# Kernel optimization log

Hardware: AMD Instinct MI355X
Metric: run time of the kernel (lower is better)

The kernel has to match this reference:

```python
"""Hybrid streaming encoder trunk: one inference step for two request groups that share weights.

Per layer (DEPTH layers):
  h = RMSNorm(x) * (1 + scale1(c)) + shift1(c)
  z = h @ w_in + b_in, one combined projection whose columns are split between the mLSTM branch,
      the HGRN2 branch and the two per-channel merge gates
  mLSTM branch (8 heads x 256): causal depthwise conv (width 4) + SiLU on q/k columns, exponential
      input gate, sigmoid forget gate, running-max stabiliser, chunkwise-parallel matrix memory,
      per-head RMSNorm, sigmoid output gate, projection to D_MODEL
  HGRN2 branch (16 heads, key/forget dim 128, value dim 128): forget gate with layer-wise lower bound,
      key = 1 - forget, chunkwise gated linear recurrence, per-head RMSNorm, sigmoid output gate,
      projection to D_MODEL
  merged = sigmoid(gA) * branchA + sigmoid(gB) * branchB ; x += gate1(c) * (merged @ w_o)
  h = RMSNorm(x) * (1 + scale2(c)) + shift2(c) ; x += gate2(c) * (relu(h @ w_up)^2 @ w_down)
Final RMSNorm.

All recurrences are exact per-frame causal recurrences; chunks of CHUNK frames are only a blocking
device, so a frame reads itself and earlier frames (which is within the chunk-causal reach).

Inputs:
  x_prompt (BATCH, SEQ, D_MODEL)          first SEQ frames of BATCH new streams (positions 0..SEQ-1)
  x_sample (DEC_BATCH, DEC_SEQ, D_MODEL)  next frames of DEC_BATCH running streams (positions PAST_LEN..)
  cache_conv    (DEPTH, DEC_BATCH, CONV_W-1, 2*MA_WIDTH)   last pre-conv mLSTM q/k rows
  state_mlstm_C (DEPTH, DEC_BATCH, MA_HEADS, MA_HEAD_DIM, MA_HEAD_DIM)  stabilised matrix memory
  state_mlstm_n (DEPTH, DEC_BATCH, MA_HEADS, MA_HEAD_DIM)  stabilised normaliser
  state_mlstm_m (DEPTH, DEC_BATCH, MA_HEADS)               running-max stabiliser
  state_hgrn    (DEPTH, DEC_BATCH, HB_HEADS, HB_KEY_DIM, HB_VAL_DIM)  HGRN2 expanded state
  c_prompt (BATCH, D_MODEL), c_sample (DEC_BATCH, D_MODEL)  conditioning vectors
  weights with leading DEPTH axis (final_g is (D_MODEL,))
Returns the tuple
  (y_prompt (BATCH, SEQ, D_MODEL), y_sample (DEC_BATCH, DEC_SEQ, D_MODEL),
   conv_p (DEPTH, BATCH, CONV_W-1, 2*MA_WIDTH), C_p (DEPTH, BATCH, MA_HEADS, MA_HEAD_DIM, MA_HEAD_DIM),
   n_p (DEPTH, BATCH, MA_HEADS, MA_HEAD_DIM), m_p (DEPTH, BATCH, MA_HEADS),
   S_p (DEPTH, BATCH, HB_HEADS, HB_KEY_DIM, HB_VAL_DIM),
   conv_s, C_s, n_s, m_s, S_s  (same layouts with DEC_BATCH))
"""
import jax, jax.numpy as jnp
from jax import lax
import numpy as np

D_MODEL = 2048
BATCH = 4
SEQ = 4096
DEPTH = 4
DEC_BATCH = 8
DEC_SEQ = 16

CHUNK = 64
MA_HEADS = 8
MA_HEAD_DIM = 256
MA_WIDTH = MA_HEADS * MA_HEAD_DIM
CONV_W = 4
HB_HEADS = 16
HB_KEY_DIM = 128
HB_VAL_DIM = 128
HB_WIDTH = HB_HEADS * HB_KEY_DIM
HB_VWIDTH = HB_HEADS * HB_VAL_DIM
D_FF = 4 * D_MODEL
N_IN = 4 * MA_WIDTH + 2 * HB_WIDTH + 2 * HB_VWIDTH + 2 * D_MODEL + 2 * MA_HEADS
EPS = 1e-6
NEG = -1e30


def rmsnorm(x, g):
    xf = x.astype(jnp.float32)
    y = xf * lax.rsqrt(jnp.mean(xf * xf, axis=-1, keepdims=True) + EPS)
    return (y * g.astype(jnp.float32)).astype(x.dtype)


def head_rmsnorm(h, g):
    y = h * lax.rsqrt(jnp.mean(h * h, axis=-1, keepdims=True) + EPS)
    return y.reshape(h.shape[:2] + (-1,)) * g.astype(jnp.float32)


def to_chunks(a, L):
    B, T = a.shape[:2]
    return jnp.swapaxes(a.reshape((B, T // L, L) + a.shape[2:]), 0, 1)


def from_chunks(a):
    a = jnp.swapaxes(a, 0, 1)
    return a.reshape((a.shape[0], a.shape[1] * a.shape[2]) + a.shape[3:])


def causal_dwconv(buf, u, w, b):
    full = jnp.concatenate([buf.astype(jnp.float32), u], axis=1)
    T = u.shape[1]
    wf = w.astype(jnp.float32)
    y = b.astype(jnp.float32) + full[:, 0:T] * wf[0]
    for j in range(1, CONV_W):
        y = y + full[:, j:j + T] * wf[j]
    return y, full[:, -(CONV_W - 1):]


def mlstm_step(carry, inp):
    c_mat, n_vec, m_run = carry
    q, k, v, ig, lf = inp
    L = q.shape[1]
    mask = jnp.tril(jnp.ones((L, L), dtype=bool))
    b = jnp.swapaxes(jnp.cumsum(lf, axis=1), 1, 2)
    igt = jnp.swapaxes(ig, 1, 2)
    log_d = jnp.where(mask, b[..., :, None] - b[..., None, :] + igt[..., None, :], NEG)
    log_inter = b + m_run[..., None]
    m_t = jnp.maximum(log_inter, jnp.max(log_d, axis=-1))
    d = jnp.exp(log_d - m_t[..., None])
    w_inter = jnp.exp(log_inter - m_t)
    s = jnp.einsum('blhd,bshd->bhls', q, k) * d
    num = (jnp.einsum('bhls,bshv->blhv', s, v)
           + jnp.swapaxes(w_inter, 1, 2)[..., None] * jnp.einsum('blhd,bhdv->blhv', q, c_mat))
    qn = jnp.sum(s, axis=-1) + w_inter * jnp.einsum('blhd,bhd->bhl', q, n_vec)
    denom = jnp.maximum(jnp.abs(qn), jnp.exp(-m_t))
    h = num / jnp.swapaxes(denom, 1, 2)[..., None]
    w_last = jnp.swapaxes(d[..., -1, :], 1, 2)[..., None]
    decay = w_inter[..., -1]
    c_new = decay[..., None, None] * c_mat + jnp.einsum('bshd,bshv->bhdv', k * w_last, v)
    n_new = decay[..., None] * n_vec + jnp.sum(k * w_last, axis=1)
    return (c_new, n_new, m_t[..., -1]), h


def mlstm_scan(q, k, v, ig, lf, c0, n0, m0):
    L = min(CHUNK, q.shape[1])
    xs = (to_chunks(q, L), to_chunks(k, L), to_chunks(v, L), to_chunks(ig, L), to_chunks(lf, L))
    init = (c0.astype(jnp.float32), n0.astype(jnp.float32), m0.astype(jnp.float32))
    (c1, n1, m1), h = lax.scan(mlstm_step, init, xs)
    return from_chunks(h), c1, n1, m1


def hgrn_step(s_mat, inp):
    q, k, v, lf = inp
    L = q.shape[1]
    mask = jnp.tril(jnp.ones((L, L), dtype=bool))[:, :, None, None]
    b = jnp.cumsum(lf, axis=1)
    decay = jnp.exp(jnp.where(mask, b[:, :, None] - b[:, None, :], NEG))
    a = jnp.einsum('btshd,bshd->bhts', decay * q[:, :, None], k)
    o = jnp.einsum('bhts,bshv->bthv', a, v) + jnp.einsum('bthd,bhdv->bthv', q * jnp.exp(b), s_mat)
    b_last = b[:, -1]
    s_new = (jnp.exp(b_last)[..., None] * s_mat
             + jnp.einsum('bshd,bshv->bhdv', k * jnp.exp(b_last[:, None] - b), v))
    return s_new, o


def hgrn_scan(q, k, v, lf, s0):
    L = min(CHUNK, q.shape[1])
    xs = (to_chunks(q, L), to_chunks(k, L), to_chunks(v, L), to_chunks(lf, L))
    s1, o = lax.scan(hgrn_step, s0.astype(jnp.float32), xs)
    return from_chunks(o), s1


def mixer_block(h, conv_buf, c0, n0, m0, s0, lb, w_in, b_in, conv_w, conv_b,
                ma_norm, hb_norm, w_br_a, w_br_b, w_o):
    B, T, _ = h.shape
    dt = h.dtype
    z = (h @ w_in + b_in).astype(jnp.float32)
    cuts = [int(i) for i in np.cumsum([2 * MA_WIDTH, MA_WIDTH, MA_WIDTH, HB_WIDTH, HB_WIDTH,
                                      HB_VWIDTH, HB_VWIDTH, D_MODEL, D_MODEL, MA_HEADS])]
    qk_a, v_a, o_a, q_b, f_b, i_b, og_b, g_a, g_b, ig_a, fg_a = jnp.split(z, cuts, axis=-1)
    qk_a, new_buf = causal_dwconv(conv_buf, qk_a, conv_w, conv_b)
    q_a, k_a = jnp.split(jax.nn.silu(qk_a), 2, axis=-1)
    q_a = q_a.reshape(B, T, MA_HEADS, MA_HEAD_DIM)
    k_a = k_a.reshape(B, T, MA_HEADS, MA_HEAD_DIM) * (MA_HEAD_DIM ** -0.5)
    v_a = v_a.reshape(B, T, MA_HEADS, MA_HEAD_DIM)
    h_a, c1, n1, m1 = mlstm_scan(q_a, k_a, v_a, ig_a, jax.nn.log_sigmoid(fg_a), c0, n0, m0)
    y_a = head_rmsnorm(h_a, ma_norm) * jax.nn.sigmoid(o_a)
    lb = lb.astype(jnp.float32)
    f_gate = lb + (1.0 - lb) * jax.nn.sigmoid(f_b)
    log_f = jnp.log(f_gate)
    k_b = (1.0 - lb) * jax.nn.sigmoid(-f_b)
    q_b = jax.nn.silu(q_b)
    hshape = (B, T, HB_HEADS, HB_KEY_DIM)
    h_b, s1 = hgrn_scan(q_b.reshape(hshape), k_b.reshape(hshape),
                        i_b.reshape(B, T, HB_HEADS, HB_VAL_DIM), log_f.reshape(hshape), s0)
    y_b = head_rmsnorm(h_b, hb_norm) * jax.nn.sigmoid(og_b)
    merged = (jax.nn.sigmoid(g_a) * (y_a.astype(dt) @ w_br_a)
              + jax.nn.sigmoid(g_b) * (y_b.astype(dt) @ w_br_b))
    out = merged.astype(dt) @ w_o
    return out, new_buf, c1, n1, m1, s1


def trunk(x, c, conv_c, st_c, st_n, st_m, st_s, lb_all, ada_w, ada_b, norm1_g, norm2_g,
          w_in, b_in, conv_w, conv_b, ma_norm, hb_norm, w_br_a, w_br_b, w_o, w_up, w_down, final_g):
    cs = jax.nn.silu(c)
    bufs, cms, nvs, mrs, sms = [], [], [], [], []
    for l in range(DEPTH):
        mod = (cs @ ada_w[l] + ada_b[l])[:, None, :]
        sh1, sc1, g1, sh2, sc2, g2 = jnp.split(mod, 6, axis=-1)
        h = rmsnorm(x, norm1_g[l]) * (1 + sc1) + sh1
        out, buf, c1, n1, m1, s1 = mixer_block(h, conv_c[l], st_c[l], st_n[l], st_m[l], st_s[l], lb_all[l],
                                               w_in[l], b_in[l], conv_w[l], conv_b[l], ma_norm[l], hb_norm[l],
                                               w_br_a[l], w_br_b[l], w_o[l])
        x = x + (g1 * out).astype(x.dtype)
        h = rmsnorm(x, norm2_g[l]) * (1 + sc2) + sh2
        u = jnp.square(jax.nn.relu(h @ w_up[l]))
        x = x + (g2 * (u @ w_down[l])).astype(x.dtype)
        bufs.append(buf); cms.append(c1); nvs.append(n1); mrs.append(m1); sms.append(s1)
    y = rmsnorm(x, final_g)
    return y, jnp.stack(bufs), jnp.stack(cms), jnp.stack(nvs), jnp.stack(mrs), jnp.stack(sms)


def setup_inputs(seed: int = 0) -> dict:
    key = jax.random.key(seed)
    ks = jax.random.split(key, 32)
    f32 = jnp.float32

    def nrm(k, shape, s):
        return jax.random.normal(k, shape, f32) * s

    D = D_MODEL
    b_in = nrm(ks[13], (DEPTH, N_IN), 0.02)
    fg_off = jax.random.uniform(ks[14], (DEPTH, MA_HEADS), f32, minval=3.0, maxval=6.0)
    b_in = b_in.at[:, N_IN - MA_HEADS:].add(fg_off)
    return {
        'x_prompt': nrm(ks[0], (BATCH, SEQ, D), 1.0),
        'x_sample': nrm(ks[1], (DEC_BATCH, DEC_SEQ, D), 1.0),
        'cache_conv': nrm(ks[2], (DEPTH, DEC_BATCH, CONV_W - 1, 2 * MA_WIDTH), 1.0),
        'state_mlstm_C': nrm(ks[3], (DEPTH, DEC_BATCH, MA_HEADS, MA_HEAD_DIM, MA_HEAD_DIM), 0.1),
        'state_mlstm_n': nrm(ks[4], (DEPTH, DEC_BATCH, MA_HEADS, MA_HEAD_DIM), 0.1),
        'state_mlstm_m': nrm(ks[5], (DEPTH, DEC_BATCH, MA_HEADS), 1.0),
        'state_hgrn': nrm(ks[6], (DEPTH, DEC_BATCH, HB_HEADS, HB_KEY_DIM, HB_VAL_DIM), 0.3),
        'c_prompt': nrm(ks[7], (BATCH, D), 1.0),
        'c_sample': nrm(ks[8], (DEC_BATCH, D), 1.0),
        'ada_w': nrm(ks[9], (DEPTH, D, 6 * D), 0.5 * D ** -0.5),
        'ada_b': nrm(ks[10], (DEPTH, 6 * D), 0.02),
        'norm1_g': 1.0 + nrm(ks[11], (DEPTH, D), 0.02),
        'norm2_g': 1.0 + nrm(ks[12], (DEPTH, D), 0.02),
        'w_in': nrm(ks[15], (DEPTH, D, N_IN), D ** -0.5),
        'b_in': b_in,
        'conv_w': nrm(ks[16], (DEPTH, CONV_W, 2 * MA_WIDTH), 0.5),
        'conv_b': nrm(ks[17], (DEPTH, 2 * MA_WIDTH), 0.02),
        'ma_norm': 1.0 + nrm(ks[18], (DEPTH, MA_WIDTH), 0.02),
        'hgrn_lb_raw': nrm(ks[19], (DEPTH, HB_WIDTH), 1.0),
        'hb_norm': 1.0 + nrm(ks[20], (DEPTH, HB_VWIDTH), 0.02),
        'w_br_a': nrm(ks[21], (DEPTH, MA_WIDTH, D), MA_WIDTH ** -0.5),
        'w_br_b': nrm(ks[22], (DEPTH, HB_VWIDTH, D), HB_VWIDTH ** -0.5),
        'w_o': nrm(ks[23], (DEPTH, D, D), D ** -0.5),
        'w_up': nrm(ks[24], (DEPTH, D, D_FF), D ** -0.5),
        'w_down': nrm(ks[25], (DEPTH, D_FF, D), D_FF ** -0.5),
        'final_g': 1.0 + nrm(ks[26], (D,), 0.02),
    }


def reference(x_prompt, x_sample, cache_conv, state_mlstm_C, state_mlstm_n, state_mlstm_m, state_hgrn,
              c_prompt, c_sample, ada_w, ada_b, norm1_g, norm2_g, w_in, b_in, conv_w, conv_b, ma_norm,
              hgrn_lb_raw, hb_norm, w_br_a, w_br_b, w_o, w_up, w_down, final_g):
    lb_sm = jax.nn.softmax(hgrn_lb_raw.astype(jnp.float32), axis=0)
    lb_all = jnp.cumsum(lb_sm, axis=0) - lb_sm[0]
    weights = (ada_w, ada_b, norm1_g, norm2_g, w_in, b_in, conv_w, conv_b, ma_norm, hb_norm,
               w_br_a, w_br_b, w_o, w_up, w_down, final_g)
    bp = x_prompt.shape[0]
    f32 = jnp.float32
    z_conv = jnp.zeros((DEPTH, bp, CONV_W - 1, 2 * MA_WIDTH), f32)
    z_c = jnp.zeros((DEPTH, bp, MA_HEADS, MA_HEAD_DIM, MA_HEAD_DIM), f32)
    z_n = jnp.zeros((DEPTH, bp, MA_HEADS, MA_HEAD_DIM), f32)
    z_m = jnp.zeros((DEPTH, bp, MA_HEADS), f32)
    z_s = jnp.zeros((DEPTH, bp, HB_HEADS, HB_KEY_DIM, HB_VAL_DIM), f32)
    y_prompt, conv_p, c_p, n_p, m_p, s_p = trunk(x_prompt, c_prompt, z_conv, z_c, z_n, z_m, z_s,
                                                 lb_all, *weights)
    y_sample, conv_s, c_s, n_s, m_s, s_s = trunk(x_sample, c_sample, cache_conv, state_mlstm_C,
                                                 state_mlstm_n, state_mlstm_m, state_hgrn,
                                                 lb_all, *weights)
    return (y_prompt, y_sample, conv_p, c_p, n_p, m_p, s_p, conv_s, c_s, n_s, m_s, s_s)
```

## Files before the change

### kernel.hip

```cpp
#include <hip/hip_runtime.h>
#include <cstdio>
#include <cstdint>
#ifndef MK_PER_PHASE
#define MK_PER_PHASE 0
#endif
namespace pg8 {
#define PG8_LAS __attribute__((address_space(3)))
typedef unsigned short bf16_t;
typedef short bf16x8 __attribute__((ext_vector_type(8)));
typedef float f32x4 __attribute__((ext_vector_type(4)));
typedef unsigned u32x4 __attribute__((ext_vector_type(4)));
constexpr int BM = 256, BK = 64, HALF = 128, HTB = HALF * BK * 2  , STAGE_BYTES = 8 * HTB, NXCD = 8, WGM = 8;

__host__ __device__ __forceinline__ int lds_byte(int r, int c) { const int st = (r >> 4) * 2 + (c >> 5), rr = r & 15, cc = c & 31, ob = rr * 64 + cc * 2; return st * 1024 + (ob ^ (((ob >> 9) & 1) << 5)); }
__host__ __device__ __forceinline__ void stage_rc(int b, int& R, int& C) { const int st = b / 1024, sb = b % 1024, swz = sb ^ (((sb >> 9) & 1) << 5); R = (st >> 1) * 16 + swz / 64; C = (st & 1) * 32 + (swz % 64) / 2; }
__host__ __device__ __forceinline__ int perm32(int rho) { const int n = rho >> 4, i = rho & 15; return 8 * (i >> 2) + 4 * n + (i & 3); }

struct Unit { int pm, pn; };
struct Gemm { const bf16_t* A; const bf16_t* Bt; int M, N, K; };

struct StaticOrder {
    int nM, nN, nwg, G, c;
    __host__ __device__ void init(int M, int N, int G_, int c_) { nM = M / BM; nN = N / BM; nwg = nM * nN; G = G_; c = c_; }
    __host__ __device__ bool next(int i, Unit& u) const {
        const long L = (long)i * G + c; if (L >= nwg) return false;
        int wgid = (int)L; { const int q = nwg / NXCD, r = nwg % NXCD, xcd = wgid % NXCD, off = wgid / NXCD; wgid = (xcd < r ? xcd * (q + 1) : r * (q + 1) + (xcd - r) * q) + off; }
        const int nig = WGM * nN, gid = wgid / nig, fm = gid * WGM, gsz = (nM - fm) < WGM ? (nM - fm) : WGM;
        u.pm = fm + ((wgid % nig) % gsz); u.pn = (wgid % nig) / gsz; return true;
    }
    __device__ __forceinline__ void a_ready(const Unit&) const {}
    __device__ __forceinline__ void done(const Unit&) const {}
};

__device__ __forceinline__ unsigned cvt_pk_bf16(float lo, float hi) { unsigned r; asm volatile("v_cvt_pk_bf16_f32 %0, %1, %2" : "=v"(r) : "v"(lo), "v"(hi)); return r; }
typedef float f32x2 __attribute__((ext_vector_type(2)));
template <class Epi, class Sched, bool ALIGN_EPI = false, bool SP2 = false>
__device__ __forceinline__ void gemm_phase(PG8_LAS unsigned char* lds, const Gemm g, const Sched& S, const Epi& E) {
    int tid_ = threadIdx.x; asm volatile("" : "+v"(tid_));
    const int tid = tid_, wid = __builtin_amdgcn_readfirstlane(tid >> 6), lane = tid & 63, wr = wid >> 2, wc = wid & 3, fr = lane & 15, fq = lane >> 4;
    const int K = g.K, nt = K / BK;
    unsigned voffA[2], voffB[2];
#pragma unroll
    for (int i = 0; i < 2; ++i) { int R, C; stage_rc(tid * 16 + i * 8192, R, C); const int Rb = Epi::PERM ? ((R & ~31) + perm32(R & 31)) : R;
        voffA[i] = (unsigned)(R * K + C) * 2u; voffB[i] = (unsigned)(Rb * K + C) * 2u; }
    const size_t kstep = (size_t)(BK * 2);
    const size_t hstep = (size_t)HALF * K * 2;
    const size_t tstep = 2 * hstep;
    const unsigned ldsw = (unsigned)wid * 1024u;
    const int aoff = lds_byte(wr * 64 + fr, fq * 8), boff = lds_byte(wc * 32 + fr, fq * 8);
#define PG8_SA(b, h) (((b) * 2 + (h)) * HTB)
#define PG8_SB(b, h) ((4 + (b) * 2 + (h)) * HTB)
#define PG8_STAGE(bufoff, gbase, voff) do { _Pragma("unroll") for (int _i = 0; _i < 2; ++_i) \
        __builtin_amdgcn_global_load_lds((const unsigned*)((const char*)(gbase) + (voff)[_i]), (PG8_LAS unsigned*)(lds + (bufoff) + ldsw + _i * 8192), 16, 0, 0); } while (0)
#define PG8_LDA(dst, b, h) do { _Pragma("unroll") for (int m = 0; m < 4; ++m) _Pragma("unroll") for (int k = 0; k < 2; ++k) dst[m][k] = *(const PG8_LAS bf16x8*)(lds + PG8_SA(b, h) + aoff + m * 2048 + k * 1024); } while (0)
#define PG8_LDB(dst, b, h) do { _Pragma("unroll") for (int n = 0; n < 2; ++n) _Pragma("unroll") for (int k = 0; k < 2; ++k) dst[n][k] = *(const PG8_LAS bf16x8*)(lds + PG8_SB(b, h) + boff + n * 2048 + k * 1024); } while (0)
#define PG8_MMA(ai, bj, At, Bt) do { __builtin_amdgcn_s_setprio(1); _Pragma("unroll") for (int m = 0; m < 4; ++m) _Pragma("unroll") for (int n = 0; n < 2; ++n) _Pragma("unroll") for (int k = 0; k < 2; ++k) \
        acc[ai][bj][m][n] = __builtin_amdgcn_mfma_f32_16x16x32_bf16(Bt[n][k], At[m][k], acc[ai][bj][m][n], 0, 0, 0); __builtin_amdgcn_s_setprio(0); } while (0)
#define PG8_WAIT_V(n) asm volatile("s_waitcnt vmcnt(" #n ")" ::: "memory")
#define PG8_WAIT_L(n) asm volatile("s_waitcnt lgkmcnt(" #n ")" ::: "memory")
#define PG8_BAR __builtin_amdgcn_s_barrier()
#define PG8_SCHED __builtin_amdgcn_sched_barrier(0)
    Unit cur, nxt; int ui = 0;
    if (!S.next(0, cur)) return;
    f32x4 acc[2][2][4][2];
#pragma unroll
    for (int a = 0; a < 2; ++a)
#pragma unroll
        for (int b = 0; b < 2; ++b)
#pragma unroll
            for (int m = 0; m < 4; ++m)
#pragma unroll
                for (int n = 0; n < 2; ++n) acc[a][b][m][n] = (f32x4){0.f, 0.f, 0.f, 0.f};
    bf16x8 At[4][2], B0[2][2], B1[2][2];
    const char* cA = (const char*)g.A + (size_t)cur.pm * tstep; const char* cB = (const char*)g.Bt + (size_t)cur.pn * tstep;
    S.a_ready(cur);
    if constexpr (SP2) {
        PG8_STAGE(PG8_SB(0, 0), cB, voffB); PG8_STAGE(PG8_SB(0, 1), cB + hstep, voffB); PG8_STAGE(PG8_SA(0, 0), cA, voffA); PG8_STAGE(PG8_SA(0, 1), cA + hstep, voffA);
        if (wr == 1) PG8_BAR;
        PG8_WAIT_V(2); PG8_BAR;
        PG8_STAGE(PG8_SB(1, 0), cB + kstep, voffB); PG8_STAGE(PG8_SA(1, 0), cA + kstep, voffA); PG8_STAGE(PG8_SB(1, 1), cB + hstep + kstep, voffB);
        PG8_WAIT_V(6); PG8_BAR;
    } else {
        PG8_STAGE(PG8_SB(0, 0), cB, voffB); PG8_STAGE(PG8_SA(0, 0), cA, voffA); PG8_STAGE(PG8_SB(0, 1), cB + hstep, voffB); PG8_STAGE(PG8_SA(0, 1), cA + hstep, voffA);
        if (wr == 1) PG8_BAR;
        PG8_WAIT_V(4); PG8_BAR;
        PG8_STAGE(PG8_SB(1, 0), cB + kstep, voffB); PG8_STAGE(PG8_SA(1, 0), cA + kstep, voffA); PG8_STAGE(PG8_SB(1, 1), cB + hstep + kstep, voffB);
        PG8_WAIT_V(6); PG8_BAR;
    }
    for (;;) {
        const bool has_next = S.next(ui + 1, nxt);
        const char* nA = has_next ? (const char*)g.A + (size_t)nxt.pm * tstep : cA; const char* nB = has_next ? (const char*)g.Bt + (size_t)nxt.pn * tstep : cB;
        for (int t = 0; t < nt; t += 2) {
            const bool last = (t == nt - 2);
            const char* a1 = cA + (size_t)(t + 1) * kstep;
            const char* a2 = last ? nA : cA + (size_t)(t + 2) * kstep; const char* b2 = last ? nB : cB + (size_t)(t + 2) * kstep;
            const char* a3 = a2 + kstep; const char* b3 = b2 + kstep;
            if (last && has_next) S.a_ready(nxt);
            if constexpr (SP2) {
            PG8_LDB(B0, 0, 0); PG8_LDB(B1, 0, 1); PG8_SCHED; PG8_LDA(At, 0, 0); PG8_STAGE(PG8_SA(1, 1), a1 + hstep, voffA);
            PG8_WAIT_V(8); PG8_WAIT_L(0); PG8_BAR; PG8_MMA(0, 0, At, B0); PG8_MMA(0, 1, At, B1); PG8_BAR; PG8_SCHED;
            PG8_LDA(At, 0, 1); PG8_STAGE(PG8_SB(0, 0), b2, voffB); PG8_STAGE(PG8_SB(0, 1), b2 + hstep, voffB); PG8_STAGE(PG8_SA(0, 0), a2, voffA);
            PG8_WAIT_V(8); PG8_WAIT_L(0); PG8_BAR; PG8_MMA(1, 0, At, B0); PG8_MMA(1, 1, At, B1); PG8_BAR; PG8_SCHED;
            PG8_LDB(B0, 1, 0); PG8_LDB(B1, 1, 1); PG8_SCHED; PG8_LDA(At, 1, 0); PG8_STAGE(PG8_SA(0, 1), a2 + hstep, voffA);
            PG8_WAIT_V(8); PG8_WAIT_L(0); PG8_BAR; PG8_MMA(0, 0, At, B0); PG8_MMA(0, 1, At, B1); PG8_BAR; PG8_SCHED;
            PG8_LDA(At, 1, 1); PG8_STAGE(PG8_SB(1, 0), b3, voffB); PG8_STAGE(PG8_SB(1, 1), b3 + hstep, voffB); PG8_STAGE(PG8_SA(1, 0), a3, voffA);
            PG8_WAIT_V(8); PG8_WAIT_L(0); PG8_BAR; PG8_MMA(1, 0, At, B0); PG8_MMA(1, 1, At, B1); PG8_BAR; PG8_SCHED;
            } else {
            PG8_LDB(B0, 0, 0); PG8_SCHED; PG8_LDA(At, 0, 0); PG8_STAGE(PG8_SA(1, 1), a1 + hstep, voffA);
            PG8_WAIT_L(8); PG8_BAR; PG8_WAIT_L(0); PG8_MMA(0, 0, At, B0); PG8_BAR; PG8_SCHED;
            PG8_LDB(B1, 0, 1); PG8_STAGE(PG8_SB(0, 0), b2, voffB);
            PG8_BAR; PG8_WAIT_L(0); PG8_MMA(0, 1, At, B1); PG8_BAR;
            PG8_LDA(At, 0, 1); PG8_STAGE(PG8_SA(0, 0), a2, voffA);
            PG8_BAR; PG8_WAIT_L(0); PG8_MMA(1, 0, At, B0); PG8_BAR; PG8_SCHED;
            PG8_STAGE(PG8_SB(0, 1), b2 + hstep, voffB);
            PG8_WAIT_V(6); PG8_BAR; PG8_MMA(1, 1, At, B1); PG8_BAR;
            PG8_LDB(B0, 1, 0); PG8_SCHED; PG8_LDA(At, 1, 0); PG8_STAGE(PG8_SA(0, 1), a2 + hstep, voffA);
            PG8_WAIT_L(8); PG8_BAR; PG8_WAIT_L(0); PG8_MMA(0, 0, At, B0); PG8_BAR; PG8_SCHED;
            PG8_LDB(B1, 1, 1); PG8_STAGE(PG8_SB(1, 0), b3, voffB);
            PG8_BAR; PG8_WAIT_L(0); PG8_MMA(0, 1, At, B1); PG8_BAR;
            PG8_LDA(At, 1, 1); PG8_STAGE(PG8_SA(1, 0), a3, voffA);
            PG8_BAR; PG8_WAIT_L(0); PG8_MMA(1, 0, At, B0); PG8_BAR; PG8_SCHED;
            PG8_STAGE(PG8_SB(1, 1), b3 + hstep, voffB);
            PG8_WAIT_V(6); PG8_BAR; PG8_MMA(1, 1, At, B1); PG8_BAR;
            }
        }
        if constexpr (ALIGN_EPI) { if (wr == 0) PG8_BAR; }
        if constexpr (!Epi::AFTER_DRAIN) { E(acc, cur, wr, wc, fr, fq); S.done(cur); }
        if (!has_next) break;
#pragma unroll
        for (int a = 0; a < 2; ++a)
#pragma unroll
            for (int b = 0; b < 2; ++b)
#pragma unroll
                for (int m = 0; m < 4; ++m)
#pragma unroll
                    for (int n = 0; n < 2; ++n) acc[a][b][m][n] = (f32x4){0.f, 0.f, 0.f, 0.f};
        cur = nxt; cA = nA; cB = nB; ++ui;
        if constexpr (ALIGN_EPI) { if (wr == 1) PG8_BAR; }
    }
    PG8_WAIT_V(0);
    if constexpr (!ALIGN_EPI) { if (wr == 0) PG8_BAR; }
    PG8_BAR;
    if constexpr (Epi::AFTER_DRAIN) { E.fused(acc, cur, wr, wc, fr, fq, lds, wid, lane); S.done(cur); }
#undef PG8_SA
#undef PG8_SB
#undef PG8_STAGE
#undef PG8_LDA
#undef PG8_LDB
#undef PG8_MMA
#undef PG8_WAIT_V
#undef PG8_WAIT_L
#undef PG8_BAR
#undef PG8_SCHED
}
}

constexpr int D = 2048, NB = 4, SEQ = 4096, DEPTH = 4, NSB = 8, SSEQ = 16;
constexpr int MPR = NB * SEQ;
constexpr int MS = NSB * SSEQ;
constexpr int M = MPR + MS;
constexpr int MP = 16640;
constexpr int NIN = 20496, NINP = 20736;
constexpr int DFF = 8192;
constexpr int ZQK = 0, ZVA = 4096, ZOA = 6144, ZQB = 8192, ZFB = 10240, ZIB = 12288, ZOGB = 14336, ZGA = 16384, ZGB = 18432, ZGT = 20480;
constexpr int MODW = 6 * D;
constexpr float EPS = 1e-6f;
constexpr int NCHUNKS = NB * (SEQ / 64) + NSB;

__device__ __forceinline__ int row_batch(int r) { int b = r < MPR ? (r >> 12) : 4 + ((r - MPR) >> 4); return b > 11 ? 11 : b; }
__device__ __forceinline__ float bf2f(unsigned short b) { return __uint_as_float(((unsigned)b) << 16); }
__device__ __forceinline__ float sigm(float x) { return 1.0f / (1.0f + __expf(-x)); }

namespace pg8 {
__device__ __forceinline__ void unpack8(const u32x4 w, float (&f)[8]) {
    f[0] = __uint_as_float(w.x << 16); f[1] = __uint_as_float(w.x & 0xffff0000u); f[2] = __uint_as_float(w.y << 16); f[3] = __uint_as_float(w.y & 0xffff0000u);
    f[4] = __uint_as_float(w.z << 16); f[5] = __uint_as_float(w.z & 0xffff0000u); f[6] = __uint_as_float(w.w << 16); f[7] = __uint_as_float(w.w & 0xffff0000u);
}
struct EpiZ {
    static constexpr bool PERM = true, AFTER_DRAIN = false;
    bf16_t* Z; const float* bias; float* G;
    __device__ __forceinline__ void operator()(const f32x4 (&acc)[2][2][4][2], const Unit& u, int wr, int wc, int fr, int fq) const {
        const int row0 = u.pm * BM + wr * 64 + fr, col0 = u.pn * BM + wc * 32 + 8 * fq;
        f32x4 bv[2][2];
#pragma unroll
        for (int bj = 0; bj < 2; ++bj)
#pragma unroll
            for (int n = 0; n < 2; ++n) bv[bj][n] = *(const f32x4*)(bias + col0 + bj * HALF + 4 * n);
        const bool gates = (u.pn == 80) && (wc == 0) && (fq < 2);
#pragma unroll
        for (int ai = 0; ai < 2; ++ai)
#pragma unroll
            for (int m = 0; m < 4; ++m) { const int row = row0 + ai * HALF + m * 16; bf16_t* rowp = Z + (size_t)row * NINP + col0;
#pragma unroll
                for (int bj = 0; bj < 2; ++bj) { const f32x4 v0 = acc[ai][bj][m][0] + bv[bj][0], v1 = acc[ai][bj][m][1] + bv[bj][1];
                    u32x4 w; w.x = cvt_pk_bf16(v0[0], v0[1]); w.y = cvt_pk_bf16(v0[2], v0[3]); w.z = cvt_pk_bf16(v1[0], v1[1]); w.w = cvt_pk_bf16(v1[2], v1[3]);
                    *(u32x4*)(rowp + bj * HALF) = w;
                    if (bj == 0 && gates) { float* gp = G + (size_t)row * 16 + 8 * fq; *(f32x4*)gp = v0; *(f32x4*)(gp + 4) = v1; } } }
    }
};
struct EpiGateTmp {
    static constexpr bool PERM = true, AFTER_DRAIN = false;
    const bf16_t* Zg; float* T;
    __device__ __forceinline__ void operator()(const f32x4 (&acc)[2][2][4][2], const Unit& u, int wr, int wc, int fr, int fq) const {
        const int row0 = u.pm * BM + wr * 64 + fr, col0 = u.pn * BM + wc * 32 + 8 * fq;
#pragma unroll
        for (int ai = 0; ai < 2; ++ai)
#pragma unroll
            for (int m = 0; m < 4; ++m) { const int row = row0 + ai * HALF + m * 16;
#pragma unroll
                for (int bj = 0; bj < 2; ++bj) { const int c = col0 + bj * HALF; float gz[8]; unpack8(*(const u32x4*)(Zg + (size_t)row * NINP + c), gz);
                    f32x4 v0 = acc[ai][bj][m][0], v1 = acc[ai][bj][m][1];
#pragma unroll
                    for (int j = 0; j < 4; ++j) { v0[j] *= sigm(gz[j]); v1[j] *= sigm(gz[4 + j]); }
                    float* tp = T + (size_t)row * D + c; *(f32x4*)tp = v0; *(f32x4*)(tp + 4) = v1; } }
    }
};
struct EpiMerge {
    static constexpr bool PERM = true, AFTER_DRAIN = false;
    const bf16_t* Zg; const float* T; bf16_t* O;
    __device__ __forceinline__ void operator()(const f32x4 (&acc)[2][2][4][2], const Unit& u, int wr, int wc, int fr, int fq) const {
        const int row0 = u.pm * BM + wr * 64 + fr, col0 = u.pn * BM + wc * 32 + 8 * fq;
#pragma unroll
        for (int ai = 0; ai < 2; ++ai)
#pragma unroll
            for (int m = 0; m < 4; ++m) { const int row = row0 + ai * HALF + m * 16;
#pragma unroll
                for (int bj = 0; bj < 2; ++bj) { const int c = col0 + bj * HALF; float gz[8]; unpack8(*(const u32x4*)(Zg + (size_t)row * NINP + c), gz);
                    const float* tp = T + (size_t)row * D + c; f32x4 v0 = *(const f32x4*)tp, v1 = *(const f32x4*)(tp + 4);
#pragma unroll
                    for (int j = 0; j < 4; ++j) { v0[j] += acc[ai][bj][m][0][j] * sigm(gz[j]); v1[j] += acc[ai][bj][m][1][j] * sigm(gz[4 + j]); }
                    u32x4 w; w.x = cvt_pk_bf16(v0[0], v0[1]); w.y = cvt_pk_bf16(v0[2], v0[3]); w.z = cvt_pk_bf16(v1[0], v1[1]); w.w = cvt_pk_bf16(v1[2], v1[3]);
                    *(u32x4*)(O + (size_t)row * D + c) = w; } }
    }
};
struct EpiResid {
    static constexpr bool PERM = false, AFTER_DRAIN = false;
    float* X; const float* gate;
    __device__ __forceinline__ void operator()(const f32x4 (&acc)[2][2][4][2], const Unit& u, int wr, int wc, int fr, int fq) const {
        const int row0 = u.pm * BM + wr * 64 + fr, col0 = u.pn * BM + wc * 32 + 4 * fq;
#pragma unroll
        for (int ai = 0; ai < 2; ++ai)
#pragma unroll
            for (int m = 0; m < 4; ++m) { const int row = row0 + ai * HALF + m * 16; const float* gp = gate + (size_t)row_batch(row) * MODW + col0; float* xp = X + (size_t)row * D + col0;
#pragma unroll
                for (int bj = 0; bj < 2; ++bj)
#pragma unroll
                    for (int n = 0; n < 2; ++n) { const int o = bj * HALF + n * 16; const f32x4 gv = *(const f32x4*)(gp + o), xv = *(const f32x4*)(xp + o); *(f32x4*)(xp + o) = xv + gv * acc[ai][bj][m][n]; }
                asm volatile("" ::: "memory"); }
    }
};
struct EpiRelu2 {
    static constexpr bool PERM = true, AFTER_DRAIN = false;
    bf16_t* O; int ldc;
    __device__ __forceinline__ void operator()(const f32x4 (&acc)[2][2][4][2], const Unit& u, int wr, int wc, int fr, int fq) const {
        const int row0 = u.pm * BM + wr * 64 + fr, col0 = u.pn * BM + wc * 32 + 8 * fq;
#pragma unroll
        for (int ai = 0; ai < 2; ++ai)
#pragma unroll
            for (int m = 0; m < 4; ++m) { bf16_t* rowp = O + (size_t)(row0 + ai * HALF + m * 16) * ldc + col0;
#pragma unroll
                for (int bj = 0; bj < 2; ++bj) { f32x4 v0 = acc[ai][bj][m][0], v1 = acc[ai][bj][m][1];
#pragma unroll
                    for (int j = 0; j < 4; ++j) { const float a = fmaxf(v0[j], 0.f), b = fmaxf(v1[j], 0.f); v0[j] = a * a; v1[j] = b * b; }
                    u32x4 w; w.x = cvt_pk_bf16(v0[0], v0[1]); w.y = cvt_pk_bf16(v0[2], v0[3]); w.z = cvt_pk_bf16(v1[0], v1[1]); w.w = cvt_pk_bf16(v1[2], v1[3]);
                    *(u32x4*)(rowp + bj * HALF) = w; } }
    }
};
}

constexpr size_t MiB = 1u << 20;
constexpr size_t WS_CTL = 0, CTL_ZERO_BYTES = 1 * MiB;
constexpr size_t WS_MOD = 1 * MiB;
constexpr size_t WS_LB = 4 * MiB;
constexpr size_t WS_BIN = 4 * MiB + 65536;
constexpr size_t WS_E1 = 5 * MiB, WS_E2 = 8 * MiB;
constexpr size_t WS_G = 11 * MiB;
constexpr size_t WS_W = 16 * MiB;
constexpr size_t W_WIN = 0, W_WBA = 81 * MiB, W_WBB = 89 * MiB, W_WO = 97 * MiB, W_WUP = 105 * MiB, W_WDN = 137 * MiB, W_LAYER = 169 * MiB;
constexpr size_t WS_X = 692 * MiB;
constexpr size_t WS_H = 822 * MiB;
constexpr size_t WS_Z = 887 * MiB;
constexpr size_t WS_QA = 1546 * MiB;
constexpr size_t WS_KA = 1611 * MiB;
constexpr size_t WS_QB = 1676 * MiB;
constexpr size_t WS_KB = 1741 * MiB;
constexpr size_t WS_HA = 1806 * MiB;
constexpr size_t WS_HB = 1936 * MiB;
constexpr size_t WS_END = 2066 * MiB;
static_assert((size_t)NINP * D * 2 <= 81 * MiB && (size_t)MP * NINP * 2 <= (WS_QA - WS_Z) && (size_t)MP * D * 2 == 65 * MiB && WS_W + 4 * W_LAYER <= WS_X, "ws map");
constexpr int CW_BAR = 4096;

constexpr size_t O_YP = 0, O_YS = O_YP + (size_t)MPR * D, O_CONVP = O_YS + (size_t)MS * D, O_CP = O_CONVP + (size_t)DEPTH * NB * 3 * 4096,
    O_NP = O_CP + (size_t)DEPTH * NB * 8 * 65536, O_MP = O_NP + (size_t)DEPTH * NB * 8 * 256, O_SP = O_MP + (size_t)DEPTH * NB * 8,
    O_CONVS = O_SP + (size_t)DEPTH * NB * 16 * 16384, O_CS = O_CONVS + (size_t)DEPTH * NSB * 3 * 4096, O_NS = O_CS + (size_t)DEPTH * NSB * 8 * 65536,
    O_MS = O_NS + (size_t)DEPTH * NSB * 8 * 256, O_SS = O_MS + (size_t)DEPTH * NSB * 8, O_END = O_SS + (size_t)DEPTH * NSB * 16 * 16384;

constexpr int RING_OFF = 0, RING_BYTES = 131072;
constexpr int LDS_BYTES = 147456;
constexpr int MISC_OFF = LDS_BYTES - 256;
constexpr int SC_Q = 0, SC_K = 33792, SC_VT = 67584, SC_VW = 79104, SC_CT = 90624, SC_P = 132864, SC_END = 142080;
constexpr int LQB = 528;
constexpr int LVB = 144;
constexpr int HS_Q = 0, HS_K = 17408, HS_VT = 34816, HS_ST = 44032, HS_P = 61440;
constexpr int LHB = 272;
static_assert(SC_END <= MISC_OFF, "LDS map");

#define GAS __attribute__((address_space(1)))
#define LAS __attribute__((address_space(3)))
#define DI __device__ __forceinline__
typedef unsigned short bf16;
typedef float f32x4 __attribute__((ext_vector_type(4)));
typedef unsigned u32x2 __attribute__((ext_vector_type(2)));
typedef unsigned u32x4 __attribute__((ext_vector_type(4)));
typedef short bf16x8 __attribute__((ext_vector_type(8)));
typedef GAS unsigned gu32;
#define RLX_AGENT __ATOMIC_RELAXED, __HIP_MEMORY_SCOPE_AGENT
#define LDS_WAIT() asm volatile("s_waitcnt lgkmcnt(0)" ::: "memory")
#define VM_WAIT() asm volatile("s_waitcnt vmcnt(0)" ::: "memory")
DI unsigned f2bf(float f) { unsigned u = __float_as_uint(f); return (u + 0x7fffu + ((u >> 16) & 1u)) >> 16; }
DI unsigned pk2(float lo, float hi) { return f2bf(lo) | (f2bf(hi) << 16); }
DI float wave_sum(float v) {
#pragma unroll
    for (int o = 1; o < 64; o <<= 1) v += __shfl_xor(v, o);
    return v;
}
DI float logsig(float x) { return fminf(x, 0.f) - __logf(1.0f + __expf(-fabsf(x))); }
#define XB_TMO      128
#define XB_XCNT(j)  (256  + 64 * (j))
#define XB_XSUB(j)  (1280 + 64 * (j))
#define XB_XGEN(j)  (2304 + 64 * (j))
#define XB_TOP      3328
#define XB_TOPGEN   3392
#define XCD_BAR_WORDS 3456
#define XB_SPIN_CAP (1u << 18)

__device__ __forceinline__ unsigned xb_ld(unsigned* p)              { return __hip_atomic_load(p, __ATOMIC_RELAXED, __HIP_MEMORY_SCOPE_AGENT); }
__device__ __forceinline__ unsigned xb_add(unsigned* p, unsigned v) { return __hip_atomic_fetch_add(p, v, __ATOMIC_RELAXED, __HIP_MEMORY_SCOPE_AGENT); }
__device__ __forceinline__ unsigned xb_xcc_id() { return (unsigned)__builtin_amdgcn_s_getreg((3 << 11) | 20) & 0xFu; }
#define XB_SPIN(cond, bar) do { unsigned _sp = 0; while (cond) { __builtin_amdgcn_s_sleep(1); \
    if ((++_sp & 255u) == 0u) { if (xb_ld(&(bar)[XB_TMO])) break; if (_sp > XB_SPIN_CAP) { atomicAdd(&(bar)[XB_TMO], 1u); break; } } } } while (0)

struct XcdBarrier {
    unsigned* bar; unsigned x;
    volatile LAS unsigned* st;
};

__device__ __forceinline__ XcdBarrier xcd_barrier_post(unsigned* bar, volatile LAS unsigned* st) {
    XcdBarrier b; b.bar = bar; b.x = xb_xcc_id(); b.st = st;
    if (threadIdx.x == 0) (void)xb_add(&bar[XB_XCNT(b.x)], 1u);
    return b;
}
__device__ __forceinline__ void xcd_barrier_complete(unsigned* bar, unsigned x, unsigned& nloc, unsigned& nx) {
    const unsigned G = gridDim.x * gridDim.y * gridDim.z;
    unsigned sum, cnt, mine, sp = 0u;
    for (;;) {
        sum = 0u; cnt = 0u; mine = 0u;
#pragma unroll
        for (unsigned j = 0; j < 16; ++j) { const unsigned c = xb_ld(&bar[XB_XCNT(j)]); sum += c; cnt += (c > 0u) ? 1u : 0u; mine = (j == x) ? c : mine; }
        if (sum == G) break;
        __builtin_amdgcn_s_sleep(1);
        if ((++sp & 255u) == 0u) { if (xb_ld(&bar[XB_TMO])) break; if (sp > XB_SPIN_CAP) { atomicAdd(&bar[XB_TMO], 1u); break; } }
    }
    nloc = mine > 0u ? mine : 1u; nx = cnt > 0u ? cnt : 1u;
}

__device__ __forceinline__ void xcd_barrier(const XcdBarrier& b) {
    asm volatile("s_waitcnt vmcnt(0)" ::: "memory");
    __syncthreads();
    if (threadIdx.x == 0) {
        unsigned* bar = b.bar;
        __builtin_amdgcn_s_waitcnt(0);
        unsigned nloc = b.st[0], nx = b.st[1];
        if (nloc == 0u) { xcd_barrier_complete(bar, b.x, nloc, nx); b.st[0] = nloc; b.st[1] = nx; }
        const unsigned old = xb_add(&bar[XB_XSUB(b.x)], 1u);
        const unsigned gen = old / nloc;
        if (old + 1u == (gen + 1u) * nloc) {
            __builtin_amdgcn_fence(__ATOMIC_RELEASE, "agent");
            asm volatile("s_waitcnt vmcnt(0)" ::: "memory");
            const unsigned og = xb_add(&bar[XB_TOP], 1u);
            const unsigned tg = og / nx;
            if (og + 1u == (tg + 1u) * nx) xb_add(&bar[XB_TOPGEN], 1u);
            else XB_SPIN(xb_ld(&bar[XB_TOPGEN]) == tg, bar);
            __builtin_amdgcn_fence(__ATOMIC_ACQUIRE, "agent");
            xb_add(&bar[XB_XGEN(b.x)], 1u);
            asm volatile("s_waitcnt vmcnt(0)" ::: "memory");
        } else {
            XB_SPIN(xb_ld(&bar[XB_XGEN(b.x)]) == gen, bar);
            __builtin_amdgcn_fence(__ATOMIC_ACQUIRE, "agent");
            asm volatile("s_waitcnt vmcnt(0)" ::: "memory");
        }
    }
    __syncthreads();
}

struct Ctx { LAS unsigned char* lds; unsigned char* ws; const float* const* in; float* out; int tid, lane, wave, G, bid; };

DI void p0_transpose_item(const float* W, int K, int Nsrc, int Npad, bf16* WT, LAS float* scr, int item, int lane) {
    const int nblk = Npad / 32, kb = item / nblk, nb = item % nblk, k0 = 64 * kb, n0 = 32 * nb;
    const int n = n0 + (lane & 31); const bool ok = n < Nsrc;
#pragma unroll 8
    for (int i = 0; i < 32; ++i) { const int kk = 2 * i + (lane >> 5); scr[kk * 33 + (lane & 31)] = ok ? W[(size_t)(k0 + kk) * Nsrc + n] : 0.f; }
    LDS_WAIT(); asm volatile("" ::: "memory");
    const int c = lane & 7;
#pragma unroll
    for (int j = 0; j < 4; ++j) { const int nn = (lane >> 3) + 8 * j; const LAS float* s = scr + (8 * c) * 33 + nn;
        u32x4 o; o.x = pk2(s[0 * 33], s[1 * 33]); o.y = pk2(s[2 * 33], s[3 * 33]); o.z = pk2(s[4 * 33], s[5 * 33]); o.w = pk2(s[6 * 33], s[7 * 33]);
        *(GAS u32x4*)(WT + (size_t)(n0 + nn) * K + k0 + 8 * c) = o; }
    LDS_WAIT(); asm volatile("" ::: "memory");
}

DI void p0_prologue(const Ctx& F) {
    const float* const* in = F.in;
    const int gw = F.bid * 8 + F.wave, NGW = F.G * 8;
    const int gt = F.bid * 512 + F.tid, NGT = F.G * 512;
    {
        LAS float* scr = (LAS float*)(F.lds + F.wave * 16384);
        constexpr int I0 = 32 * (NINP / 32), I1 = 32 * 64, I4 = 32 * 256, I5 = 128 * 64, IL = I0 + 3 * I1 + I4 + I5;
        for (int it = gw; it < DEPTH * IL; it += NGW) {
            const int l = it / IL; int r = it % IL;
            unsigned char* wl = F.ws + WS_W + (size_t)l * W_LAYER;
            if (r < I0) { p0_transpose_item(in[13] + (size_t)l * D * NIN, D, NIN, NINP, (bf16*)(wl + W_WIN), scr, r, F.lane); continue; } r -= I0;
            if (r < I1) { p0_transpose_item(in[20] + (size_t)l * D * D, D, D, D, (bf16*)(wl + W_WBA), scr, r, F.lane); continue; } r -= I1;
            if (r < I1) { p0_transpose_item(in[21] + (size_t)l * D * D, D, D, D, (bf16*)(wl + W_WBB), scr, r, F.lane); continue; } r -= I1;
            if (r < I1) { p0_transpose_item(in[22] + (size_t)l * D * D, D, D, D, (bf16*)(wl + W_WO), scr, r, F.lane); continue; } r -= I1;
            if (r < I4) { p0_transpose_item(in[23] + (size_t)l * D * DFF, D, DFF, DFF, (bf16*)(wl + W_WUP), scr, r, F.lane); continue; } r -= I4;
            p0_transpose_item(in[24] + (size_t)l * DFF * D, DFF, D, D, (bf16*)(wl + W_WDN), scr, r, F.lane);
        }
    }
    __syncthreads();
    {
        LAS float* csT = (LAS float*)F.lds;
        LAS float* red = (LAS float*)(F.lds + 98304);
        for (int i = F.tid; i < 12 * D; i += 512) { const int r = i / D, k = i % D; const float c = r < 4 ? in[7][r * D + k] : in[8][(r - 4) * D + k]; csT[k * 12 + r] = c * sigm(c); }
        __syncthreads();
        float* MOD = (float*)(F.ws + WS_MOD);
        for (int u = F.bid; u < DEPTH * (MODW / 64); u += F.G) {
            const int l = u / (MODW / 64), j = (u % (MODW / 64)) * 64 + F.lane;
            const float* wp = in[9] + (size_t)l * D * MODW + (size_t)(256 * F.wave) * MODW + j;
            float acc[12];
#pragma unroll
            for (int r = 0; r < 12; ++r) acc[r] = 0.f;
#pragma unroll 8
            for (int k = 0; k < 256; ++k) { const float w = wp[(size_t)k * MODW]; const LAS f32x4* cp = (const LAS f32x4*)(csT + (256 * F.wave + k) * 12);
                const f32x4 c0 = cp[0], c1 = cp[1], c2 = cp[2];
                acc[0] += c0[0] * w; acc[1] += c0[1] * w; acc[2] += c0[2] * w; acc[3] += c0[3] * w; acc[4] += c1[0] * w; acc[5] += c1[1] * w; acc[6] += c1[2] * w; acc[7] += c1[3] * w;
                acc[8] += c2[0] * w; acc[9] += c2[1] * w; acc[10] += c2[2] * w; acc[11] += c2[3] * w; }
#pragma unroll
            for (int r = 0; r < 12; ++r) red[(F.wave * 12 + r) * 64 + F.lane] = acc[r];
            __syncthreads();
            for (int i = F.tid; i < 12 * 64; i += 512) { const int r = i / 64, c = i % 64; float s = 0.f;
#pragma unroll
                for (int w = 0; w < 8; ++w) s += red[(w * 12 + r) * 64 + c];
                const int jj = (u % (MODW / 64)) * 64 + c; MOD[((size_t)l * 12 + r) * MODW + jj] = s + in[10][(size_t)l * MODW + jj]; }
            __syncthreads();
        }
    }
    {
        f32x4* X4 = (f32x4*)(F.ws + WS_X); const f32x4* xp = (const f32x4*)in[0]; const f32x4* xs = (const f32x4*)in[1];
        const size_t n_p = (size_t)MPR * D / 4, n_s = (size_t)MS * D / 4, n_all = (size_t)MP * D / 4;
        for (size_t i = gt; i < n_all; i += NGT) X4[i] = i < n_p ? xp[i] : (i < n_p + n_s ? xs[i - n_p] : (f32x4){0.f, 0.f, 0.f, 0.f});
        const size_t pad0 = (size_t)M * D * 2 / 16, pad1 = (size_t)MP * D * 2 / 16;
        u32x4* h4 = (u32x4*)(F.ws + WS_H); u32x4* a4 = (u32x4*)(F.ws + WS_QA); u32x4* b4 = (u32x4*)(F.ws + WS_KA);
        for (size_t i = pad0 + gt; i < pad1; i += NGT) { const u32x4 z = {0u, 0u, 0u, 0u}; h4[i] = z; a4[i] = z; b4[i] = z; }
    }
    {
        float* LB = (float*)(F.ws + WS_LB);
        for (int d = gt; d < 2048; d += NGT) { float r[4], mx = -1e30f;
#pragma unroll
            for (int l = 0; l < 4; ++l) { r[l] = in[18][l * 2048 + d]; mx = fmaxf(mx, r[l]); }
            float e[4], s = 0.f;
#pragma unroll
            for (int l = 0; l < 4; ++l) { e[l] = __expf(r[l] - mx); s += e[l]; }
            const float inv = 1.0f / s; float cum = 0.f;
#pragma unroll
            for (int l = 0; l < 4; ++l) { if (l > 0) cum += e[l] * inv; LB[l * 2048 + d] = cum; } }
        float* BIN = (float*)(F.ws + WS_BIN);
        for (int i = gt; i < DEPTH * NINP; i += NGT) { const int l = i / NINP, c = i % NINP; BIN[i] = c < NIN ? in[14][(size_t)l * NIN + c] : 0.f; }
    }
}

DI void norm_phase(const Ctx& F, const float* gain, const float* modl  , int sh_off, int sc_off) {
    const int gw = F.bid * 8 + F.wave, NGW = F.G * 8;
    const float* X = (const float*)(F.ws + WS_X); bf16* H = (bf16*)(F.ws + WS_H);
    for (int row = gw; row < M; row += NGW) {
        const GAS f32x4* xr = (const GAS f32x4*)(X + (size_t)row * D) + F.lane;
        f32x4 v[8]; float ss = 0.f;
#pragma unroll
        for (int j = 0; j < 8; ++j) { v[j] = xr[64 * j]; ss += (v[j].x * v[j].x + v[j].y * v[j].y) + (v[j].z * v[j].z + v[j].w * v[j].w); }
        const float rs = rsqrtf(wave_sum(ss) * (1.0f / D) + EPS);
        const float* mb = modl + (size_t)row_batch(row) * MODW;
        GAS u32x2* o8 = (GAS u32x2*)(H + (size_t)row * D) + F.lane;
#pragma unroll
        for (int j = 0; j < 8; ++j) { const int c = 4 * F.lane + 256 * j; const f32x4 g = *(const f32x4*)(gain + c), sc = *(const f32x4*)(mb + sc_off + c), sh = *(const f32x4*)(mb + sh_off + c);
            const f32x4 y = (v[j] * rs) * g * (sc + 1.0f) + sh; u32x2 w; w.x = pk2(y.x, y.y); w.y = pk2(y.z, y.w); o8[64 * j] = w; }
    }
}
DI void final_norm_phase(const Ctx& F) {
    const int gw = F.bid * 8 + F.wave, NGW = F.G * 8;
    const float* X = (const float*)(F.ws + WS_X); const float* gain = F.in[25];
    for (int row = gw; row < M; row += NGW) {
        const GAS f32x4* xr = (const GAS f32x4*)(X + (size_t)row * D) + F.lane;
        f32x4 v[8]; float ss = 0.f;
#pragma unroll
        for (int j = 0; j < 8; ++j) { v[j] = xr[64 * j]; ss += (v[j].x * v[j].x + v[j].y * v[j].y) + (v[j].z * v[j].z + v[j].w * v[j].w); }
        const float rs = rsqrtf(wave_sum(ss) * (1.0f / D) + EPS);
        GAS f32x4* o = (GAS f32x4*)(F.out + (size_t)row * D) + F.lane;
#pragma unroll
        for (int j = 0; j < 8; ++j) { const f32x4 g = *(const f32x4*)(gain + 4 * F.lane + 256 * j); o[64 * j] = (v[j] * rs) * g; }
    }
}

DI void prep_phase(const Ctx& F, int l) {
    const bf16* Z = (const bf16*)(F.ws + WS_Z);
    bf16* QA = (bf16*)(F.ws + WS_QA); bf16* KA = (bf16*)(F.ws + WS_KA); bf16* QB = (bf16*)(F.ws + WS_QB); bf16* KB = (bf16*)(F.ws + WS_KB);
    float* E1 = (float*)(F.ws + WS_E1); float* E2 = (float*)(F.ws + WS_E2);
    const float* LB = (const float*)(F.ws + WS_LB) + l * 2048;
    constexpr int NCONV = M / 16, NHG = NCHUNKS * 4;
    for (int it = F.bid; it < NCONV + NHG; it += F.G) {
        if (it < NCONV) {
            const int r0 = it * 16, c0 = 8 * F.tid; const bool sample = r0 >= MPR;
            const int t0 = sample ? 0 : (r0 & (SEQ - 1)); const int bs = sample ? (r0 - MPR) >> 4 : (r0 >> 12);
            float w[4][8], cb[8];
#pragma unroll
            for (int j = 0; j < 4; ++j) { const f32x4 a = *(const f32x4*)(F.in[15] + ((size_t)l * 4 + j) * 4096 + c0), b = *(const f32x4*)(F.in[15] + ((size_t)l * 4 + j) * 4096 + c0 + 4);
                w[j][0] = a.x; w[j][1] = a.y; w[j][2] = a.z; w[j][3] = a.w; w[j][4] = b.x; w[j][5] = b.y; w[j][6] = b.z; w[j][7] = b.w; }
            { const f32x4 a = *(const f32x4*)(F.in[16] + (size_t)l * 4096 + c0), b = *(const f32x4*)(F.in[16] + (size_t)l * 4096 + c0 + 4);
                cb[0] = a.x; cb[1] = a.y; cb[2] = a.z; cb[3] = a.w; cb[4] = b.x; cb[5] = b.y; cb[6] = b.z; cb[7] = b.w; }
            float z0[8], z1[8], z2[8];
            if (t0 == 0) {
                if (sample) { const float* cc = F.in[2] + (((size_t)l * NSB + bs) * 3) * 4096 + c0;
#pragma unroll
                    for (int e = 0; e < 8; ++e) { z0[e] = cc[e]; z1[e] = cc[4096 + e]; z2[e] = cc[8192 + e]; } }
                else {
#pragma unroll
                    for (int e = 0; e < 8; ++e) { z0[e] = 0.f; z1[e] = 0.f; z2[e] = 0.f; } }
            } else {
                pg8::unpack8(*(const u32x4*)(Z + (size_t)(r0 - 3) * NINP + c0), z0); pg8::unpack8(*(const u32x4*)(Z + (size_t)(r0 - 2) * NINP + c0), z1); pg8::unpack8(*(const u32x4*)(Z + (size_t)(r0 - 1) * NINP + c0), z2);
            }
            const bool last = sample || (t0 + 16 == SEQ);
            float* cout = F.out + (sample ? O_CONVS + (((size_t)l * NSB + bs) * 3) * 4096 : O_CONVP + (((size_t)l * NB + bs) * 3) * 4096) + c0;
#pragma unroll
            for (int rr = 0; rr < 16; ++rr) {
                float z3[8]; pg8::unpack8(*(const u32x4*)(Z + (size_t)(r0 + rr) * NINP + c0), z3);
                float y[8];
#pragma unroll
                for (int e = 0; e < 8; ++e) { const float a = cb[e] + w[0][e] * z0[e] + w[1][e] * z1[e] + w[2][e] * z2[e] + w[3][e] * z3[e]; y[e] = a * sigm(a); }
                if (c0 < 2048) { u32x4 o; o.x = pk2(y[0], y[1]); o.y = pk2(y[2], y[3]); o.z = pk2(y[4], y[5]); o.w = pk2(y[6], y[7]); *(u32x4*)(QA + (size_t)(r0 + rr) * D + c0) = o; }
                else { u32x4 o; o.x = pk2(y[0] * 0.0625f, y[1] * 0.0625f); o.y = pk2(y[2] * 0.0625f, y[3] * 0.0625f); o.z = pk2(y[4] * 0.0625f, y[5] * 0.0625f); o.w = pk2(y[6] * 0.0625f, y[7] * 0.0625f);
                    *(u32x4*)(KA + (size_t)(r0 + rr) * D + (c0 - 2048)) = o; }
                if (last && rr >= 13) { float* cp = cout + (size_t)(rr - 13) * 4096; *(f32x4*)cp = (f32x4){z3[0], z3[1], z3[2], z3[3]}; *(f32x4*)(cp + 4) = (f32x4){z3[4], z3[5], z3[6], z3[7]}; }
#pragma unroll
                for (int e = 0; e < 8; ++e) { z0[e] = z1[e]; z1[e] = z2[e]; z2[e] = z3[e]; }
            }
        } else {
            const int hi = it - NCONV, ci = hi >> 2, d = (hi & 3) * 512 + F.tid;
            const bool sample = ci >= NB * 64; const int r0 = sample ? MPR + (ci - NB * 64) * 16 : ci * 64; const int Tv = sample ? 16 : 64;
            const float lb = LB[d], oml = 1.0f - lb;
            float bcum[64]; float run = 0.f;
#pragma unroll
            for (int t = 0; t < 64; ++t) { if (t < Tv) { const float fb = bf2f(Z[(size_t)(r0 + t) * NINP + ZFB + d]); const float f = lb + oml * sigm(fb); run += fmaxf(__logf(f), -60.0f); } bcum[t] = run; }
            const float bR = bcum[31], bE = bcum[63];
            E1[(size_t)ci * 2048 + d] = __expf(bR); E2[(size_t)ci * 2048 + d] = __expf(bE - bR);
#pragma unroll
            for (int t = 0; t < 64; ++t) { if (t < Tv) { const size_t zr = (size_t)(r0 + t) * NINP; const float fb = bf2f(Z[zr + ZFB + d]), qv = bf2f(Z[zr + ZQB + d]);
                    const float q = qv * sigm(qv) * __expf(bcum[t] - bR), k = oml * sigm(-fb) * __expf(bR - bcum[t]);
                    QB[(size_t)(r0 + t) * D + d] = (bf16)f2bf(q); KB[(size_t)(r0 + t) * D + d] = (bf16)f2bf(k); } }
        }
    }
}

DI void headnorm_phase(const Ctx& F, int l) {
    const int gw = F.bid * 8 + F.wave, NGW = F.G * 8;
    const bf16* Z = (const bf16*)(F.ws + WS_Z); const float* HA = (const float*)(F.ws + WS_HA); const float* HB = (const float*)(F.ws + WS_HB);
    bf16* YA = (bf16*)(F.ws + WS_QA); bf16* YB = (bf16*)(F.ws + WS_KA);
    const float* ga = F.in[17] + (size_t)l * 2048; const float* gb = F.in[19] + (size_t)l * 2048;
    for (int row = gw; row < M; row += NGW) {
#pragma unroll
        for (int j = 0; j < 8; ++j) {
            const int c = 256 * j + 4 * F.lane;
            { const f32x4 hv = *(const GAS f32x4*)(HA + (size_t)row * D + c); float ss = (hv.x * hv.x + hv.y * hv.y) + (hv.z * hv.z + hv.w * hv.w); ss = wave_sum(ss);
              const float rs = rsqrtf(ss * (1.0f / 256.0f) + EPS); const u32x2 oz = *(const GAS u32x2*)(Z + (size_t)row * NINP + ZOA + c); const f32x4 g = *(const f32x4*)(ga + c);
              const float o0 = sigm(__uint_as_float(oz.x << 16)), o1 = sigm(__uint_as_float(oz.x & 0xffff0000u)), o2 = sigm(__uint_as_float(oz.y << 16)), o3 = sigm(__uint_as_float(oz.y & 0xffff0000u));
              u32x2 w; w.x = pk2(hv.x * rs * g.x * o0, hv.y * rs * g.y * o1); w.y = pk2(hv.z * rs * g.z * o2, hv.w * rs * g.w * o3); *(GAS u32x2*)(YA + (size_t)row * D + c) = w; }
            { const f32x4 hv = *(const GAS f32x4*)(HB + (size_t)row * D + c); float ss = (hv.x * hv.x + hv.y * hv.y) + (hv.z * hv.z + hv.w * hv.w);
#pragma unroll
              for (int o = 1; o < 32; o <<= 1) ss += __shfl_xor(ss, o);
              const float rs = rsqrtf(ss * (1.0f / 128.0f) + EPS); const u32x2 oz = *(const GAS u32x2*)(Z + (size_t)row * NINP + ZOGB + c); const f32x4 g = *(const f32x4*)(gb + c);
              const float o0 = sigm(__uint_as_float(oz.x << 16)), o1 = sigm(__uint_as_float(oz.x & 0xffff0000u)), o2 = sigm(__uint_as_float(oz.y << 16)), o3 = sigm(__uint_as_float(oz.y & 0xffff0000u));
              u32x2 w; w.x = pk2(hv.x * rs * g.x * o0, hv.y * rs * g.y * o1); w.y = pk2(hv.z * rs * g.z * o2, hv.w * rs * g.w * o3); *(GAS u32x2*)(YB + (size_t)row * D + c) = w; }
        }
    }
}

DI bf16x8 frag(const LAS unsigned char* base, int row, int ldb, int kbyte) { return *(const LAS bf16x8*)(base + row * ldb + kbyte); }
DI bf16x8 frag_t(const LAS unsigned char* base, int k0, int ldb, int col) {
    const LAS unsigned short* p = (const LAS unsigned short*)(base + k0 * ldb + col * 2); bf16x8 r;
#pragma unroll
    for (int j = 0; j < 8; ++j) r[j] = (short)p[j * (ldb / 2)];
    return r;
}
#define MFMA16(a, b, c) __builtin_amdgcn_mfma_f32_16x16x32_bf16((a), (b), (c), 0, 0, 0)

DI void mlstm_unit(LAS unsigned char* lds, const bf16* QA, const bf16* KA, const bf16* Z, const float* G, float* HA,
                   int row0, int nchunk, int Tv, int h, int vs, const float* C0, const float* n0, const float* m0p, float* Cout, float* nout, float* mout) {
    int tid_ = threadIdx.x; asm volatile("" : "+v"(tid_));
    const int tid = tid_, lane = tid & 63, W = __builtin_amdgcn_readfirstlane(tid >> 6), g = lane >> 4, li = lane & 15;
    LAS unsigned char* Qs = lds + SC_Q; LAS unsigned char* Ks = lds + SC_K; LAS unsigned char* VT = lds + SC_VT; LAS unsigned char* VW = lds + SC_VW;
    LAS unsigned char* CTs = lds + SC_CT; LAS unsigned char* Ps = lds + SC_P;
    f32x4 cacc[2][5];
#pragma unroll
    for (int di = 0; di < 2; ++di)
#pragma unroll
        for (int vi = 0; vi < 5; ++vi)
#pragma unroll
            for (int r = 0; r < 4; ++r) { const int d = 16 * (2 * W + di) + 4 * g + r; float v = 0.f;
                if (C0) { if (vi < 4) v = C0[(size_t)d * 256 + 64 * vs + 16 * vi + li]; else if (li == 0) v = n0[d]; }
                cacc[di][vi][r] = v; }
    float m_prev = m0p ? *m0p : 0.f;
    for (int i = tid; i < 16 * 72; i += 512) { const int rr = 64 + i / 72, cc = i % 72;
        *(LAS unsigned short*)(VT + rr * LVB + cc * 2) = (rr == 64 && cc < 64) ? (unsigned short)0x3F80 : (unsigned short)0; *(LAS unsigned short*)(VW + rr * LVB + cc * 2) = 0; }
    u32x4 pq[4], pk[4], pv; float pig, pfg;
#define ML_PREFETCH(c) do { const int r0_ = row0 + 64 * (c); \
        _Pragma("unroll") for (int i = 0; i < 4; ++i) { const int idx = tid + 512 * i, rr = idx >> 5, sg = idx & 31; \
            if (rr < Tv) { pq[i] = *(const GAS u32x4*)(QA + (size_t)(r0_ + rr) * D + 256 * h + 8 * sg); pk[i] = *(const GAS u32x4*)(KA + (size_t)(r0_ + rr) * D + 256 * h + 8 * sg); } \
            else { pq[i] = (u32x4){0u, 0u, 0u, 0u}; pk[i] = (u32x4){0u, 0u, 0u, 0u}; } } \
        { const int rr = tid >> 3, sg = tid & 7; pv = rr < Tv ? *(const GAS u32x4*)(Z + (size_t)(r0_ + rr) * NINP + ZVA + 256 * h + 64 * vs + 8 * sg) : (u32x4){0u, 0u, 0u, 0u}; } \
        pig = lane < Tv ? G[(size_t)(r0_ + lane) * 16 + h] : -1e30f; pfg = lane < Tv ? G[(size_t)(r0_ + lane) * 16 + 8 + h] : 0.f; } while (0)
    ML_PREFETCH(0);
    for (int c = 0; c < nchunk; ++c) {
        const int r0 = row0 + 64 * c;
        const float igv = pig; const float lfv = lane < Tv ? logsig(pfg) : 0.f;
        float bc = lfv;
#pragma unroll
        for (int o = 1; o < 64; o <<= 1) { const float y = __shfl_up(bc, o); if (lane >= o) bc += y; }
        float gm = igv - bc;
#pragma unroll
        for (int o = 1; o < 64; o <<= 1) { const float y = __shfl_up(gm, o); if (lane >= o) gm = fmaxf(gm, y); }
        const float mt = bc + fmaxf(gm, m_prev);
        const float winter = __expf(bc + m_prev - mt), enm = __expf(-mt);
        const float m_last = __shfl(mt, 63), b_last = __shfl(bc, 63);
        const float wlast = __expf(b_last - bc + igv - m_last);
        const float decay = __shfl(winter, 63);
#pragma unroll
        for (int i = 0; i < 4; ++i) { const int idx = tid + 512 * i, rr = idx >> 5, sg = idx & 31; *(LAS u32x4*)(Qs + rr * LQB + sg * 16) = pq[i]; *(LAS u32x4*)(Ks + rr * LQB + sg * 16) = pk[i]; }
        { const int rr = tid >> 3, sg = tid & 7; const float wl = __shfl(wlast, rr); float vv[8]; pg8::unpack8(pv, vv);
#pragma unroll
          for (int j = 0; j < 8; ++j) { *(LAS unsigned short*)(VT + (8 * sg + j) * LVB + rr * 2) = (unsigned short)f2bf(vv[j]); *(LAS unsigned short*)(VW + (8 * sg + j) * LVB + rr * 2) = (unsigned short)f2bf(vv[j] * wl); } }
        if (W == 0) *(LAS unsigned short*)(VW + 64 * LVB + lane * 2) = (unsigned short)f2bf(wlast);
#pragma unroll
        for (int di = 0; di < 2; ++di)
#pragma unroll
            for (int vi = 0; vi < 5; ++vi) { u32x2 w; w.x = pk2(cacc[di][vi][0], cacc[di][vi][1]); w.y = pk2(cacc[di][vi][2], cacc[di][vi][3]);
                *(LAS u32x2*)(CTs + (16 * vi + li) * LQB + (16 * (2 * W + di) + 4 * g) * 2) = w; }
        __syncthreads();
        if (c + 1 < nchunk) ML_PREFETCH(c + 1);
        {
            const int tt = W & 3, sh = W >> 2;
            f32x4 sacc[2] = {{0.f, 0.f, 0.f, 0.f}, {0.f, 0.f, 0.f, 0.f}};
#pragma unroll
            for (int kk = 0; kk < 8; ++kk) { const bf16x8 bq = frag(Qs, 16 * tt + li, LQB, 64 * kk + 16 * g);
#pragma unroll
                for (int i = 0; i < 2; ++i) { const bf16x8 ak = frag(Ks, 16 * (2 * sh + i) + li, LQB, 64 * kk + 16 * g); sacc[i] = MFMA16(ak, bq, sacc[i]); } }
            const int t = 16 * tt + li; const float bt = __shfl(bc, t), mtt = __shfl(mt, t);
#pragma unroll
            for (int i = 0; i < 2; ++i) { float p[4];
#pragma unroll
                for (int r = 0; r < 4; ++r) { const int s = 16 * (2 * sh + i) + 4 * g + r; const float bs = __shfl(bc, s), igs = __shfl(igv, s);
                    p[r] = (s <= t) ? sacc[i][r] * __expf(bt - bs + igs - mtt) : 0.f; }
                u32x2 w; w.x = pk2(p[0], p[1]); w.y = pk2(p[2], p[3]); *(LAS u32x2*)(Ps + t * LVB + (16 * (2 * sh + i) + 4 * g) * 2) = w; }
        }
        __syncthreads();
        {
            const int tt = W & 3, vh = W >> 2; const int vt0 = 2 * vh, vt1 = 2 * vh + 1;
            f32x4 a1[3], a2[3];
#pragma unroll
            for (int i = 0; i < 3; ++i) { a1[i] = (f32x4){0.f, 0.f, 0.f, 0.f}; a2[i] = (f32x4){0.f, 0.f, 0.f, 0.f}; }
#pragma unroll
            for (int kk = 0; kk < 2; ++kk) { const bf16x8 ap = frag(Ps, 16 * tt + li, LVB, 64 * kk + 16 * g);
                a1[0] = MFMA16(ap, frag(VT, 16 * vt0 + li, LVB, 64 * kk + 16 * g), a1[0]); a1[1] = MFMA16(ap, frag(VT, 16 * vt1 + li, LVB, 64 * kk + 16 * g), a1[1]);
                a1[2] = MFMA16(ap, frag(VT, 64 + li, LVB, 64 * kk + 16 * g), a1[2]); }
#pragma unroll
            for (int kk = 0; kk < 8; ++kk) { const bf16x8 aq = frag(Qs, 16 * tt + li, LQB, 64 * kk + 16 * g);
                a2[0] = MFMA16(aq, frag(CTs, 16 * vt0 + li, LQB, 64 * kk + 16 * g), a2[0]); a2[1] = MFMA16(aq, frag(CTs, 16 * vt1 + li, LQB, 64 * kk + 16 * g), a2[1]);
                a2[2] = MFMA16(aq, frag(CTs, 64 + li, LQB, 64 * kk + 16 * g), a2[2]); }
#pragma unroll
            for (int r = 0; r < 4; ++r) { const int t = 16 * tt + 4 * g + r; const float wi = __shfl(winter, t), en = __shfl(enm, t);
                const float o2 = a1[2][r] + wi * a2[2][r]; const float qn = __shfl(o2, lane & 48); const float inv = 1.0f / fmaxf(fabsf(qn), en);
                if (t < Tv) { float* hp = HA + (size_t)(r0 + t) * D + 256 * h + 64 * vs + li; hp[16 * vt0] = (a1[0][r] + wi * a2[0][r]) * inv; hp[16 * vt1] = (a1[1][r] + wi * a2[1][r]) * inv; } }
        }
#pragma unroll
        for (int di = 0; di < 2; ++di)
#pragma unroll
            for (int vi = 0; vi < 5; ++vi) cacc[di][vi] = cacc[di][vi] * decay;
#pragma unroll
        for (int kk = 0; kk < 2; ++kk) { bf16x8 ak[2];
#pragma unroll
            for (int di = 0; di < 2; ++di) ak[di] = frag_t(Ks, 32 * kk + 8 * g, LQB, 16 * (2 * W + di) + li);
#pragma unroll
            for (int vi = 0; vi < 5; ++vi) { const bf16x8 bv = frag(VW, 16 * vi + li, LVB, 64 * kk + 16 * g);
#pragma unroll
                for (int di = 0; di < 2; ++di) cacc[di][vi] = MFMA16(ak[di], bv, cacc[di][vi]); } }
        m_prev = m_last;
        __syncthreads();
    }
#undef ML_PREFETCH
#pragma unroll
    for (int di = 0; di < 2; ++di)
#pragma unroll
        for (int r = 0; r < 4; ++r) { const int d = 16 * (2 * W + di) + 4 * g + r;
#pragma unroll
            for (int vi = 0; vi < 4; ++vi) Cout[(size_t)d * 256 + 64 * vs + 16 * vi + li] = cacc[di][vi][r];
            if (vs == 0 && li == 0) nout[d] = cacc[di][4][r]; }
    if (vs == 0 && tid == 0) *mout = m_prev;
}

DI void hgrn_unit(LAS unsigned char* lds, const bf16* QB, const bf16* KB, const bf16* Z, const float* E1, const float* E2, float* HB,
                  int row0, int nchunk, int Tv, int h, int vs, int ci0, const float* S0, float* Sout) {
    int tid_ = threadIdx.x; asm volatile("" : "+v"(tid_));
    const int tid = tid_, lane = tid & 63, W = __builtin_amdgcn_readfirstlane(tid >> 6), g = lane >> 4, li = lane & 15;
    LAS unsigned char* Qs = lds + HS_Q; LAS unsigned char* Ks = lds + HS_K; LAS unsigned char* VT = lds + HS_VT; LAS unsigned char* STs = lds + HS_ST; LAS unsigned char* Ps = lds + HS_P;
    f32x4 sacc[4];
#pragma unroll
    for (int vi = 0; vi < 4; ++vi)
#pragma unroll
        for (int r = 0; r < 4; ++r) sacc[vi][r] = S0 ? S0[(size_t)(16 * W + 4 * g + r) * 128 + 64 * vs + 16 * vi + li] : 0.f;
    u32x4 pq[2], pk[2], pv; f32x4 pe1, pe2;
#define HG_PREFETCH(c) do { const int r0_ = row0 + 64 * (c); \
        _Pragma("unroll") for (int i = 0; i < 2; ++i) { const int idx = tid + 512 * i, rr = idx >> 4, sg = idx & 15; \
            if (rr < Tv) { pq[i] = *(const GAS u32x4*)(QB + (size_t)(r0_ + rr) * D + 128 * h + 8 * sg); pk[i] = *(const GAS u32x4*)(KB + (size_t)(r0_ + rr) * D + 128 * h + 8 * sg); } \
            else { pq[i] = (u32x4){0u, 0u, 0u, 0u}; pk[i] = (u32x4){0u, 0u, 0u, 0u}; } } \
        { const int rr = tid >> 3, sg = tid & 7; pv = rr < Tv ? *(const GAS u32x4*)(Z + (size_t)(r0_ + rr) * NINP + ZIB + 128 * h + 64 * vs + 8 * sg) : (u32x4){0u, 0u, 0u, 0u}; } \
        pe1 = *(const GAS f32x4*)(E1 + (size_t)(ci0 + (c)) * 2048 + 128 * h + 16 * W + 4 * g); pe2 = *(const GAS f32x4*)(E2 + (size_t)(ci0 + (c)) * 2048 + 128 * h + 16 * W + 4 * g); } while (0)
    HG_PREFETCH(0);
    for (int c = 0; c < nchunk; ++c) {
        const int r0 = row0 + 64 * c;
        const f32x4 e2 = pe2;
        f32x4 smid[4];
#pragma unroll
        for (int vi = 0; vi < 4; ++vi) smid[vi] = sacc[vi] * pe1;
#pragma unroll
        for (int i = 0; i < 2; ++i) { const int idx = tid + 512 * i, rr = idx >> 4, sg = idx & 15; *(LAS u32x4*)(Qs + rr * LHB + sg * 16) = pq[i]; *(LAS u32x4*)(Ks + rr * LHB + sg * 16) = pk[i]; }
        { const int rr = tid >> 3, sg = tid & 7; const unsigned wv[4] = {pv.x, pv.y, pv.z, pv.w};
#pragma unroll
          for (int j = 0; j < 8; ++j) *(LAS unsigned short*)(VT + (8 * sg + j) * LVB + rr * 2) = (unsigned short)((j & 1) ? (wv[j >> 1] >> 16) : (wv[j >> 1] & 0xffffu)); }
#pragma unroll
        for (int vi = 0; vi < 4; ++vi) { u32x2 w; w.x = pk2(smid[vi][0], smid[vi][1]); w.y = pk2(smid[vi][2], smid[vi][3]); *(LAS u32x2*)(STs + (16 * vi + li) * LHB + (16 * W + 4 * g) * 2) = w; }
        __syncthreads();
        if (c + 1 < nchunk) HG_PREFETCH(c + 1);
        {
            const int tt = W & 3, sh = W >> 2;
            f32x4 a[2] = {{0.f, 0.f, 0.f, 0.f}, {0.f, 0.f, 0.f, 0.f}};
#pragma unroll
            for (int kk = 0; kk < 4; ++kk) { const bf16x8 bq = frag(Qs, 16 * tt + li, LHB, 64 * kk + 16 * g);
#pragma unroll
                for (int i = 0; i < 2; ++i) a[i] = MFMA16(frag(Ks, 16 * (2 * sh + i) + li, LHB, 64 * kk + 16 * g), bq, a[i]); }
            const int t = 16 * tt + li;
#pragma unroll
            for (int i = 0; i < 2; ++i) { float p[4];
#pragma unroll
                for (int r = 0; r < 4; ++r) { const int s = 16 * (2 * sh + i) + 4 * g + r; p[r] = (s <= t) ? a[i][r] : 0.f; }
                u32x2 w; w.x = pk2(p[0], p[1]); w.y = pk2(p[2], p[3]); *(LAS u32x2*)(Ps + t * LVB + (16 * (2 * sh + i) + 4 * g) * 2) = w; }
        }
        __syncthreads();
        {
            const int tt = W & 3, vh = W >> 2;
            f32x4 o[2] = {{0.f, 0.f, 0.f, 0.f}, {0.f, 0.f, 0.f, 0.f}};
#pragma unroll
            for (int kk = 0; kk < 2; ++kk) { const bf16x8 ap = frag(Ps, 16 * tt + li, LVB, 64 * kk + 16 * g);
#pragma unroll
                for (int i = 0; i < 2; ++i) o[i] = MFMA16(ap, frag(VT, 16 * (2 * vh + i) + li, LVB, 64 * kk + 16 * g), o[i]); }
#pragma unroll
            for (int kk = 0; kk < 4; ++kk) { const bf16x8 aq = frag(Qs, 16 * tt + li, LHB, 64 * kk + 16 * g);
#pragma unroll
                for (int i = 0; i < 2; ++i) o[i] = MFMA16(aq, frag(STs, 16 * (2 * vh + i) + li, LHB, 64 * kk + 16 * g), o[i]); }
#pragma unroll
            for (int r = 0; r < 4; ++r) { const int t = 16 * tt + 4 * g + r;
                if (t < Tv) { float* hp = HB + (size_t)(r0 + t) * D + 128 * h + 64 * vs + li; hp[16 * (2 * vh)] = o[0][r]; hp[16 * (2 * vh + 1)] = o[1][r]; } }
        }
#pragma unroll
        for (int vi = 0; vi < 4; ++vi) sacc[vi] = smid[vi];
#pragma unroll
        for (int kk = 0; kk < 2; ++kk) { const bf16x8 ak = frag_t(Ks, 32 * kk + 8 * g, LHB, 16 * W + li);
#pragma unroll
            for (int vi = 0; vi < 4; ++vi) sacc[vi] = MFMA16(ak, frag(VT, 16 * vi + li, LVB, 64 * kk + 16 * g), sacc[vi]); }
#pragma unroll
        for (int vi = 0; vi < 4; ++vi) sacc[vi] = sacc[vi] * e2;
        __syncthreads();
    }
#undef HG_PREFETCH
#pragma unroll
    for (int vi = 0; vi < 4; ++vi)
#pragma unroll
        for (int r = 0; r < 4; ++r) Sout[(size_t)(16 * W + 4 * g + r) * 128 + 64 * vs + 16 * vi + li] = sacc[vi][r];
}

DI void scan_phase(const Ctx& F, int l) {
    const bf16* Z = (const bf16*)(F.ws + WS_Z);
    const bf16* QA = (const bf16*)(F.ws + WS_QA); const bf16* KA = (const bf16*)(F.ws + WS_KA); const bf16* QB = (const bf16*)(F.ws + WS_QB); const bf16* KB = (const bf16*)(F.ws + WS_KB);
    const float* G = (const float*)(F.ws + WS_G); const float* E1 = (const float*)(F.ws + WS_E1); const float* E2 = (const float*)(F.ws + WS_E2);
    float* HA = (float*)(F.ws + WS_HA); float* HB = (float*)(F.ws + WS_HB);
    for (int u = F.bid; u < 768; u += F.G) {
        int type, idx, sample;
        if (u < 128) { type = 0; idx = u; sample = 0; } else if (u < 256) { type = 1; idx = u - 128; sample = 0; }
        else if (u < 384) { type = 1; idx = u - 256; sample = 1; } else if (u < 512) { type = 0; idx = u - 384; sample = 1; }
        else if (u < 640) { type = 1; idx = u - 512 + 128; sample = 1; } else { type = 0; idx = u - 640 + 128; sample = 1; }
        if (type == 0) {
            const int b = idx >> 5, h = (idx >> 2) & 7, vs = idx & 3;
            const size_t so = sample ? (size_t)l * NSB + b : (size_t)l * NB + b;
            const float* C0 = sample ? F.in[3] + (so * 8 + h) * 65536 : nullptr; const float* n0 = sample ? F.in[4] + (so * 8 + h) * 256 : nullptr; const float* m0 = sample ? F.in[5] + so * 8 + h : nullptr;
            float* Co = F.out + (sample ? O_CS : O_CP) + (so * 8 + h) * 65536; float* no = F.out + (sample ? O_NS : O_NP) + (so * 8 + h) * 256; float* mo = F.out + (sample ? O_MS : O_MP) + so * 8 + h;
            mlstm_unit(F.lds, QA, KA, Z, G, HA, sample ? MPR + b * SSEQ : b * SEQ, sample ? 1 : SEQ / 64, sample ? SSEQ : 64, h, vs, C0, n0, m0, Co, no, mo);
        } else {
            const int b = idx >> 5, h = (idx >> 1) & 15, vs = idx & 1;
            const size_t so = sample ? (size_t)l * NSB + b : (size_t)l * NB + b;
            const float* S0 = sample ? F.in[6] + (so * 16 + h) * 16384 : nullptr; float* So = F.out + (sample ? O_SS : O_SP) + (so * 16 + h) * 16384;
            hgrn_unit(F.lds, QB, KB, Z, E1, E2, HB, sample ? MPR + b * SSEQ : b * SEQ, sample ? 1 : SEQ / 64, sample ? SSEQ : 64, h, vs, sample ? NB * 64 + b : b * 64, S0, So);
        }
        __syncthreads();
    }
}

constexpr int NPH_LAYER = 10, NPHASES = 1 + DEPTH * NPH_LAYER + 1;
struct Args { const float* in[26]; float* out; unsigned char* ws; int ph_lo, ph_hi; };
static_assert(sizeof(Args) == 26 * 8 + 8 + 8 + 8, "Args has no padding");

__global__ void __launch_bounds__(512, 2) trunk_fwd(Args args) {
    extern __shared__ __attribute__((aligned(16))) unsigned char lds_raw[];
    Ctx F;
    F.lds = (LAS unsigned char*)lds_raw; F.ws = args.ws; F.in = args.in; F.out = args.out;
    F.tid = threadIdx.x; F.lane = F.tid & 63; F.wave = __builtin_amdgcn_readfirstlane(F.tid >> 6); F.G = gridDim.x; F.bid = blockIdx.x;
    volatile LAS unsigned* MISC = (volatile LAS unsigned*)(F.lds + MISC_OFF);
    if (F.tid < 64) MISC[F.tid] = 0u;
    __syncthreads();
    gu32* ctl = (gu32*)(F.ws + WS_CTL);
#if MK_PER_PHASE
#define GRID_BAR() do { } while (0)
#else
    XcdBarrier bar = xcd_barrier_post((unsigned*)(ctl + CW_BAR), MISC + 8);
#define GRID_BAR() xcd_barrier(bar)
#endif
    const int lo = args.ph_lo, hi = args.ph_hi;
#ifndef PH_MASK
#define PH_MASK 0xFFFFu
#endif
#define IN(k) (lo <= (k) && (k) < hi)
#define EN(j) ((PH_MASK >> (j)) & 1u)
#define BOTH(k) (IN(k) && IN((k) + 1))
    if (EN(10) && IN(0)) { p0_prologue(F); if (BOTH(0)) GRID_BAR(); }
    for (int l = 0; l < DEPTH; ++l) {
        const int pb = 1 + NPH_LAYER * l;
        { int t_ = threadIdx.x; asm volatile("" : "+v"(t_)); F.tid = t_; F.lane = t_ & 63; F.wave = __builtin_amdgcn_readfirstlane(t_ >> 6); }
        unsigned char* wl = F.ws + WS_W + (size_t)l * W_LAYER;
        const float* modl = (const float*)(F.ws + WS_MOD) + (size_t)l * 12 * MODW;
        if (EN(0) && IN(pb + 0)) { norm_phase(F, F.in[11] + (size_t)l * D, modl, 0, D); if (BOTH(pb + 0)) GRID_BAR(); }
        if (EN(1) && IN(pb + 1)) {
            pg8::Gemm gm{(const pg8::bf16_t*)(F.ws + WS_H), (const pg8::bf16_t*)(wl + W_WIN), MP, NINP, D}; pg8::StaticOrder S; S.init(MP, NINP, F.G, F.bid);
            pg8::EpiZ E{(pg8::bf16_t*)(F.ws + WS_Z), (const float*)(F.ws + WS_BIN) + (size_t)l * NINP, (float*)(F.ws + WS_G)};
            pg8::gemm_phase<pg8::EpiZ, pg8::StaticOrder, true, true>(F.lds + RING_OFF, gm, S, E);
            if (BOTH(pb + 1)) GRID_BAR();
        }
        if (EN(2) && IN(pb + 2)) { prep_phase(F, l); if (BOTH(pb + 2)) GRID_BAR(); }
        if (EN(3) && IN(pb + 3)) { scan_phase(F, l); if (BOTH(pb + 3)) GRID_BAR(); }
        if (EN(4) && IN(pb + 4)) { headnorm_phase(F, l); if (BOTH(pb + 4)) GRID_BAR(); }
        if (EN(5) && IN(pb + 5)) {
            { pg8::Gemm gm{(const pg8::bf16_t*)(F.ws + WS_KA), (const pg8::bf16_t*)(wl + W_WBB), MP, D, D}; pg8::StaticOrder S; S.init(MP, D, F.G, F.bid);
              pg8::EpiGateTmp E{(const pg8::bf16_t*)(F.ws + WS_Z) + ZGB, (float*)(F.ws + WS_HA)};
              pg8::gemm_phase<pg8::EpiGateTmp, pg8::StaticOrder, true, true>(F.lds + RING_OFF, gm, S, E); }
            VM_WAIT(); __syncthreads();
            { pg8::Gemm gm{(const pg8::bf16_t*)(F.ws + WS_QA), (const pg8::bf16_t*)(wl + W_WBA), MP, D, D}; pg8::StaticOrder S; S.init(MP, D, F.G, F.bid);
              pg8::EpiMerge E{(const pg8::bf16_t*)(F.ws + WS_Z) + ZGA, (const float*)(F.ws + WS_HA), (pg8::bf16_t*)(F.ws + WS_QB)};
              pg8::gemm_phase<pg8::EpiMerge, pg8::StaticOrder, true, true>(F.lds + RING_OFF, gm, S, E); }
            if (BOTH(pb + 5)) GRID_BAR();
        }
        if (EN(6) && IN(pb + 6)) {
            pg8::Gemm gm{(const pg8::bf16_t*)(F.ws + WS_QB), (const pg8::bf16_t*)(wl + W_WO), MP, D, D}; pg8::StaticOrder S; S.init(MP, D, F.G, F.bid);
            pg8::EpiResid E{(float*)(F.ws + WS_X), modl + 2 * D};
            pg8::gemm_phase<pg8::EpiResid, pg8::StaticOrder, true, true>(F.lds + RING_OFF, gm, S, E);
            if (BOTH(pb + 6)) GRID_BAR();
        }
        if (EN(7) && IN(pb + 7)) { norm_phase(F, F.in[12] + (size_t)l * D, modl, 3 * D, 4 * D); if (BOTH(pb + 7)) GRID_BAR(); }
        if (EN(8) && IN(pb + 8)) {
            pg8::Gemm gm{(const pg8::bf16_t*)(F.ws + WS_H), (const pg8::bf16_t*)(wl + W_WUP), MP, DFF, D}; pg8::StaticOrder S; S.init(MP, DFF, F.G, F.bid);
            pg8::EpiRelu2 E{(pg8::bf16_t*)(F.ws + WS_Z), DFF};
            pg8::gemm_phase<pg8::EpiRelu2, pg8::StaticOrder, true, true>(F.lds + RING_OFF, gm, S, E);
            if (BOTH(pb + 8)) GRID_BAR();
        }
        if (EN(9) && IN(pb + 9)) {
            pg8::Gemm gm{(const pg8::bf16_t*)(F.ws + WS_Z), (const pg8::bf16_t*)(wl + W_WDN), MP, D, DFF}; pg8::StaticOrder S; S.init(MP, D, F.G, F.bid);
            pg8::EpiResid E{(float*)(F.ws + WS_X), modl + 5 * D};
            pg8::gemm_phase<pg8::EpiResid, pg8::StaticOrder, true, true>(F.lds + RING_OFF, gm, S, E);
            if (BOTH(pb + 9)) GRID_BAR();
        }
    }
    if (EN(11) && IN(NPHASES - 1)) final_norm_phase(F);
#undef IN
#undef BOTH
}

extern "C" void kernel_launch(void* const* d_in, const int* in_sizes, int n_in, void* d_out, int out_size, void* d_ws, size_t ws_size, hipStream_t stream) {
    static int grid = 0;
    if (grid == 0) {
        if (n_in != 26 || (size_t)out_size != O_END || ws_size < WS_END) { fprintf(stderr, "kernel_launch: shape mismatch: n_in %d out %d (want %zu) ws %zu (want %zu)\n", n_in, out_size, (size_t)O_END, ws_size, (size_t)WS_END); grid = -1; return; }
        int dev = 0, cus = 0, per_cu = 0;
        if (hipGetDevice(&dev) != hipSuccess || hipDeviceGetAttribute(&cus, hipDeviceAttributeMultiprocessorCount, dev) != hipSuccess) { grid = -1; return; }
        if (hipFuncSetAttribute((const void*)trunk_fwd, hipFuncAttributeMaxDynamicSharedMemorySize, LDS_BYTES) != hipSuccess) { fprintf(stderr, "kernel_launch: hipFuncSetAttribute failed\n"); grid = -1; return; }
        if (hipOccupancyMaxActiveBlocksPerMultiprocessor(&per_cu, (const void*)trunk_fwd, 512, LDS_BYTES) != hipSuccess || per_cu < 1) fprintf(stderr, "kernel_launch: occupancy query says %d\n", per_cu);
        (void)hipGetLastError();
        grid = cus;
    }
    if (grid < 0) return;
    (void)in_sizes;
    if (hipMemsetAsync((char*)d_ws + WS_CTL, 0, CTL_ZERO_BYTES, stream) != hipSuccess) { fprintf(stderr, "kernel_launch: memset failed\n"); return; }
    Args a{};
    for (int i = 0; i < 26; ++i) a.in[i] = (const float*)d_in[i];
    a.out = (float*)d_out; a.ws = (unsigned char*)d_ws;
#if MK_PER_PHASE
    for (int p = 0; p < NPHASES; ++p) { a.ph_lo = p; a.ph_hi = p + 1; hipLaunchKernelGGL(trunk_fwd, dim3(grid), dim3(512), LDS_BYTES, stream, a); }
#else
    a.ph_lo = 0; a.ph_hi = NPHASES;
    hipLaunchKernelGGL(trunk_fwd, dim3(grid), dim3(512), LDS_BYTES, stream, a);
#endif
    const hipError_t le = hipPeekAtLastError();
    if (le != hipSuccess) fprintf(stderr, "kernel_launch: launch failed: %s\n", hipGetErrorName(le));
}
```

Measured before the change: 16.39 ms.

## Store branch outputs as bf16 via LDS staging and vectorise prologue and prep phases

The mLSTM and HGRN2 units now stage per-chunk outputs in LDS and write them to global memory as coalesced bf16 vectors instead of scattered fp32 stores, and headnorm reads them back as 8-wide bf16 vectors. The weight transpose prologue uses 64-wide tiles with float4 loads, the HGRN prep phase stages Z columns through LDS with two threads per channel splitting the chunk, and a modulation loop gets a larger unroll. A DUP_MASK debug facility for repeating phases is added, off by default. Holding the intermediates in bf16 cuts memory traffic but loses precision, and the larger LDS footprint may affect occupancy.

```diff
diff --git a/kernel.hip b/kernel.hip
--- a/kernel.hip
+++ b/kernel.hip
@@ -296,12 +296,12 @@
     O_MS = O_NS + (size_t)DEPTH * NSB * 8 * 256, O_SS = O_MS + (size_t)DEPTH * NSB * 8, O_END = O_SS + (size_t)DEPTH * NSB * 16 * 16384;
 
 constexpr int RING_OFF = 0, RING_BYTES = 131072;
-constexpr int LDS_BYTES = 147456;
+constexpr int LDS_BYTES = 155648;
 constexpr int MISC_OFF = LDS_BYTES - 256;
-constexpr int SC_Q = 0, SC_K = 33792, SC_VT = 67584, SC_VW = 79104, SC_CT = 90624, SC_P = 132864, SC_END = 142080;
+constexpr int SC_Q = 0, SC_K = 33792, SC_VT = 67584, SC_VW = 79104, SC_CT = 90624, SC_P = 132864, SC_H = 142080, SC_END = 151296;
 constexpr int LQB = 528;
 constexpr int LVB = 144;
-constexpr int HS_Q = 0, HS_K = 17408, HS_VT = 34816, HS_ST = 44032, HS_P = 61440;
+constexpr int HS_Q = 0, HS_K = 17408, HS_VT = 34816, HS_ST = 44032, HS_P = 61440, HS_H = 70656;
 constexpr int LHB = 272;
 static_assert(SC_END <= MISC_OFF, "LDS map");
 
@@ -396,15 +396,17 @@
 struct Ctx { LAS unsigned char* lds; unsigned char* ws; const float* const* in; float* out; int tid, lane, wave, G, bid; };
 
 DI void p0_transpose_item(const float* W, int K, int Nsrc, int Npad, bf16* WT, LAS float* scr, int item, int lane) {
-    const int nblk = Npad / 32, kb = item / nblk, nb = item % nblk, k0 = 64 * kb, n0 = 32 * nb;
-    const int n = n0 + (lane & 31); const bool ok = n < Nsrc;
-#pragma unroll 8
-    for (int i = 0; i < 32; ++i) { const int kk = 2 * i + (lane >> 5); scr[kk * 33 + (lane & 31)] = ok ? W[(size_t)(k0 + kk) * Nsrc + n] : 0.f; }
+    const int nblk = Npad / 64, kb = item / nblk, nb = item % nblk, k0 = 64 * kb, n0 = 64 * nb;
+    const int nq = lane & 15, kr = lane >> 4; const int n = n0 + 4 * nq; const bool ok = n < Nsrc;
+    f32x4 v[16];
+#pragma unroll
+    for (int i = 0; i < 16; ++i) v[i] = ok ? *(const GAS f32x4*)(W + (size_t)(k0 + 4 * i + kr) * Nsrc + n) : (f32x4){0.f, 0.f, 0.f, 0.f};
+#pragma unroll
+    for (int i = 0; i < 16; ++i) { LAS float* s = scr + (4 * i + kr) * 65 + 4 * nq; s[0] = v[i].x; s[1] = v[i].y; s[2] = v[i].z; s[3] = v[i].w; }
     LDS_WAIT(); asm volatile("" ::: "memory");
-    const int c = lane & 7;
-#pragma unroll
-    for (int j = 0; j < 4; ++j) { const int nn = (lane >> 3) + 8 * j; const LAS float* s = scr + (8 * c) * 33 + nn;
-        u32x4 o; o.x = pk2(s[0 * 33], s[1 * 33]); o.y = pk2(s[2 * 33], s[3 * 33]); o.z = pk2(s[4 * 33], s[5 * 33]); o.w = pk2(s[6 * 33], s[7 * 33]);
+#pragma unroll
+    for (int j = 0; j < 8; ++j) { const int pr = lane + 64 * j, nn = pr >> 3, c = pr & 7; const LAS float* s = scr + (8 * c) * 65 + nn;
+        u32x4 o; o.x = pk2(s[0 * 65], s[1 * 65]); o.y = pk2(s[2 * 65], s[3 * 65]); o.z = pk2(s[4 * 65], s[5 * 65]); o.w = pk2(s[6 * 65], s[7 * 65]);
         *(GAS u32x4*)(WT + (size_t)(n0 + nn) * K + k0 + 8 * c) = o; }
     LDS_WAIT(); asm volatile("" ::: "memory");
 }
@@ -414,8 +416,8 @@
     const int gw = F.bid * 8 + F.wave, NGW = F.G * 8;
     const int gt = F.bid * 512 + F.tid, NGT = F.G * 512;
     {
-        LAS float* scr = (LAS float*)(F.lds + F.wave * 16384);
-        constexpr int I0 = 32 * (NINP / 32), I1 = 32 * 64, I4 = 32 * 256, I5 = 128 * 64, IL = I0 + 3 * I1 + I4 + I5;
+        LAS float* scr = (LAS float*)(F.lds + F.wave * 16640);
+        constexpr int I0 = 32 * (NINP / 64), I1 = 32 * 32, I4 = 32 * 128, I5 = 128 * 32, IL = I0 + 3 * I1 + I4 + I5;
         for (int it = gw; it < DEPTH * IL; it += NGW) {
             const int l = it / IL; int r = it % IL;
             unsigned char* wl = F.ws + WS_W + (size_t)l * W_LAYER;
@@ -440,7 +442,7 @@
             float acc[12];
 #pragma unroll
             for (int r = 0; r < 12; ++r) acc[r] = 0.f;
-#pragma unroll 8
+#pragma unroll 32
             for (int k = 0; k < 256; ++k) { const float w = wp[(size_t)k * MODW]; const LAS f32x4* cp = (const LAS f32x4*)(csT + (256 * F.wave + k) * 12);
                 const f32x4 c0 = cp[0], c1 = cp[1], c2 = cp[2];
                 acc[0] += c0[0] * w; acc[1] += c0[1] * w; acc[2] += c0[2] * w; acc[3] += c0[3] * w; acc[4] += c1[0] * w; acc[5] += c1[1] * w; acc[6] += c1[2] * w; acc[7] += c1[3] * w;
@@ -515,7 +517,7 @@
     bf16* QA = (bf16*)(F.ws + WS_QA); bf16* KA = (bf16*)(F.ws + WS_KA); bf16* QB = (bf16*)(F.ws + WS_QB); bf16* KB = (bf16*)(F.ws + WS_KB);
     float* E1 = (float*)(F.ws + WS_E1); float* E2 = (float*)(F.ws + WS_E2);
     const float* LB = (const float*)(F.ws + WS_LB) + l * 2048;
-    constexpr int NCONV = M / 16, NHG = NCHUNKS * 4;
+    constexpr int NCONV = M / 16, NHG = NCHUNKS * 8;
     for (int it = F.bid; it < NCONV + NHG; it += F.G) {
         if (it < NCONV) {
             const int r0 = it * 16, c0 = 8 * F.tid; const bool sample = r0 >= MPR;
@@ -553,41 +555,71 @@
                 for (int e = 0; e < 8; ++e) { z0[e] = z1[e]; z1[e] = z2[e]; z2[e] = z3[e]; }
             }
         } else {
-            const int hi = it - NCONV, ci = hi >> 2, d = (hi & 3) * 512 + F.tid;
+            const int hi = it - NCONV, ci = hi >> 3, cbase = (hi & 7) * 256, d = F.tid & 255, hf = F.tid >> 8;
             const bool sample = ci >= NB * 64; const int r0 = sample ? MPR + (ci - NB * 64) * 16 : ci * 64; const int Tv = sample ? 16 : 64;
-            const float lb = LB[d], oml = 1.0f - lb;
-            float bcum[64]; float run = 0.f;
-#pragma unroll
-            for (int t = 0; t < 64; ++t) { if (t < Tv) { const float fb = bf2f(Z[(size_t)(r0 + t) * NINP + ZFB + d]); const float f = lb + oml * sigm(fb); run += fmaxf(__logf(f), -60.0f); } bcum[t] = run; }
-            const float bR = bcum[31], bE = bcum[63];
-            E1[(size_t)ci * 2048 + d] = __expf(bR); E2[(size_t)ci * 2048 + d] = __expf(bE - bR);
-#pragma unroll
-            for (int t = 0; t < 64; ++t) { if (t < Tv) { const size_t zr = (size_t)(r0 + t) * NINP; const float fb = bf2f(Z[zr + ZFB + d]), qv = bf2f(Z[zr + ZQB + d]);
-                    const float q = qv * sigm(qv) * __expf(bcum[t] - bR), k = oml * sigm(-fb) * __expf(bR - bcum[t]);
-                    QB[(size_t)(r0 + t) * D + d] = (bf16)f2bf(q); KB[(size_t)(r0 + t) * D + d] = (bf16)f2bf(k); } }
+            LAS unsigned char* FBs = F.lds; LAS unsigned char* QBs = F.lds + 32768; LAS float* xch = (LAS float*)(F.lds + 65536);
+#pragma unroll
+            for (int i = 0; i < 4; ++i) { const int idx = F.tid + 512 * i, rr = idx >> 5, sg = idx & 31;
+                if (rr < Tv) { *(LAS u32x4*)(FBs + rr * 512 + sg * 16) = *(const GAS u32x4*)(Z + (size_t)(r0 + rr) * NINP + ZFB + cbase + 8 * sg);
+                               *(LAS u32x4*)(QBs + rr * 512 + sg * 16) = *(const GAS u32x4*)(Z + (size_t)(r0 + rr) * NINP + ZQB + cbase + 8 * sg); } }
+            __syncthreads();
+            const float lb = LB[cbase + d], oml = 1.0f - lb;
+            float bc[32]; float run = 0.f;
+#pragma unroll
+            for (int i = 0; i < 32; ++i) { const int t = 32 * hf + i;
+                if (t < Tv) { const float fb = fminf(fmaxf(bf2f(*(const LAS unsigned short*)(FBs + t * 512 + d * 2)), -30.f), 30.f); const float f = lb + oml / (1.0f + __expf(-fb)); run += fmaxf(__logf(f), -60.0f); }
+                bc[i] = run; }
+            if (hf == 0) xch[d] = run;
+            __syncthreads();
+            const float base = hf ? xch[d] : 0.f; const float bR = hf ? base : run;
+            if (hf) { E1[(size_t)ci * 2048 + cbase + d] = __expf(bR); E2[(size_t)ci * 2048 + cbase + d] = __expf(run); }
+#pragma unroll
+            for (int i = 0; i < 32; ++i) { const int t = 32 * hf + i;
+                if (t < Tv) { const float fb = fminf(fmaxf(bf2f(*(const LAS unsigned short*)(FBs + t * 512 + d * 2)), -30.f), 30.f), qv = bf2f(*(const LAS unsigned short*)(QBs + t * 512 + d * 2));
+                    const float e = __expf(-fb), s = 1.0f / (1.0f + e), bt = base + bc[i];
+                    const float q = qv * sigm(qv) * __expf(bt - bR), k = oml * e * s * __expf(bR - bt);
+                    *(LAS unsigned short*)(QBs + t * 512 + d * 2) = (unsigned short)f2bf(q); *(LAS unsigned short*)(FBs + t * 512 + d * 2) = (unsigned short)f2bf(k); } }
+            __syncthreads();
+#pragma unroll
+            for (int i = 0; i < 4; ++i) { const int idx = F.tid + 512 * i, rr = idx >> 5, sg = idx & 31;
+                if (rr < Tv) { *(GAS u32x4*)(QB + (size_t)(r0 + rr) * D + cbase + 8 * sg) = *(const LAS u32x4*)(QBs + rr * 512 + sg * 16);
+                               *(GAS u32x4*)(KB + (size_t)(r0 + rr) * D + cbase + 8 * sg) = *(const LAS u32x4*)(FBs + rr * 512 + sg * 16); } }
+            __syncthreads();
         }
     }
 }
 
 DI void headnorm_phase(const Ctx& F, int l) {
     const int gw = F.bid * 8 + F.wave, NGW = F.G * 8;
-    const bf16* Z = (const bf16*)(F.ws + WS_Z); const float* HA = (const float*)(F.ws + WS_HA); const float* HB = (const float*)(F.ws + WS_HB);
+    const bf16* Z = (const bf16*)(F.ws + WS_Z); const bf16* HA = (const bf16*)(F.ws + WS_HA); const bf16* HB = (const bf16*)(F.ws + WS_HB);
     bf16* YA = (bf16*)(F.ws + WS_QA); bf16* YB = (bf16*)(F.ws + WS_KA);
     const float* ga = F.in[17] + (size_t)l * 2048; const float* gb = F.in[19] + (size_t)l * 2048;
     for (int row = gw; row < M; row += NGW) {
-#pragma unroll
-        for (int j = 0; j < 8; ++j) {
-            const int c = 256 * j + 4 * F.lane;
-            { const f32x4 hv = *(const GAS f32x4*)(HA + (size_t)row * D + c); float ss = (hv.x * hv.x + hv.y * hv.y) + (hv.z * hv.z + hv.w * hv.w); ss = wave_sum(ss);
-              const float rs = rsqrtf(ss * (1.0f / 256.0f) + EPS); const u32x2 oz = *(const GAS u32x2*)(Z + (size_t)row * NINP + ZOA + c); const f32x4 g = *(const f32x4*)(ga + c);
-              const float o0 = sigm(__uint_as_float(oz.x << 16)), o1 = sigm(__uint_as_float(oz.x & 0xffff0000u)), o2 = sigm(__uint_as_float(oz.y << 16)), o3 = sigm(__uint_as_float(oz.y & 0xffff0000u));
-              u32x2 w; w.x = pk2(hv.x * rs * g.x * o0, hv.y * rs * g.y * o1); w.y = pk2(hv.z * rs * g.z * o2, hv.w * rs * g.w * o3); *(GAS u32x2*)(YA + (size_t)row * D + c) = w; }
-            { const f32x4 hv = *(const GAS f32x4*)(HB + (size_t)row * D + c); float ss = (hv.x * hv.x + hv.y * hv.y) + (hv.z * hv.z + hv.w * hv.w);
+        u32x4 ha[4], hb[4], oa[4], ob[4];
+#pragma unroll
+        for (int j = 0; j < 4; ++j) { const int c = 512 * j + 8 * F.lane;
+            ha[j] = *(const GAS u32x4*)(HA + (size_t)row * D + c); hb[j] = *(const GAS u32x4*)(HB + (size_t)row * D + c);
+            oa[j] = *(const GAS u32x4*)(Z + (size_t)row * NINP + ZOA + c); ob[j] = *(const GAS u32x4*)(Z + (size_t)row * NINP + ZOGB + c); }
+#pragma unroll
+        for (int j = 0; j < 4; ++j) { const int c = 512 * j + 8 * F.lane;
+            { float hv[8], ov[8]; pg8::unpack8(ha[j], hv); pg8::unpack8(oa[j], ov); float ss = 0.f;
+#pragma unroll
+              for (int e = 0; e < 8; ++e) ss += hv[e] * hv[e];
 #pragma unroll
               for (int o = 1; o < 32; o <<= 1) ss += __shfl_xor(ss, o);
-              const float rs = rsqrtf(ss * (1.0f / 128.0f) + EPS); const u32x2 oz = *(const GAS u32x2*)(Z + (size_t)row * NINP + ZOGB + c); const f32x4 g = *(const f32x4*)(gb + c);
-              const float o0 = sigm(__uint_as_float(oz.x << 16)), o1 = sigm(__uint_as_float(oz.x & 0xffff0000u)), o2 = sigm(__uint_as_float(oz.y << 16)), o3 = sigm(__uint_as_float(oz.y & 0xffff0000u));
-              u32x2 w; w.x = pk2(hv.x * rs * g.x * o0, hv.y * rs * g.y * o1); w.y = pk2(hv.z * rs * g.z * o2, hv.w * rs * g.w * o3); *(GAS u32x2*)(YB + (size_t)row * D + c) = w; }
+              const float rs = rsqrtf(ss * (1.0f / 256.0f) + EPS); const f32x4 g0 = *(const f32x4*)(ga + c), g1 = *(const f32x4*)(ga + c + 4); float y[8];
+#pragma unroll
+              for (int e = 0; e < 8; ++e) y[e] = hv[e] * rs * (e < 4 ? g0[e] : g1[e - 4]) * sigm(ov[e]);
+              u32x4 w; w.x = pk2(y[0], y[1]); w.y = pk2(y[2], y[3]); w.z = pk2(y[4], y[5]); w.w = pk2(y[6], y[7]); *(GAS u32x4*)(YA + (size_t)row * D + c) = w; }
+            { float hv[8], ov[8]; pg8::unpack8(hb[j], hv); pg8::unpack8(ob[j], ov); float ss = 0.f;
+#pragma unroll
+              for (int e = 0; e < 8; ++e) ss += hv[e] * hv[e];
+#pragma unroll
+              for (int o = 1; o < 16; o <<= 1) ss += __shfl_xor(ss, o);
+              const float rs = rsqrtf(ss * (1.0f / 128.0f) + EPS); const f32x4 g0 = *(const f32x4*)(gb + c), g1 = *(const f32x4*)(gb + c + 4); float y[8];
+#pragma unroll
+              for (int e = 0; e < 8; ++e) y[e] = hv[e] * rs * (e < 4 ? g0[e] : g1[e - 4]) * sigm(ov[e]);
+              u32x4 w; w.x = pk2(y[0], y[1]); w.y = pk2(y[2], y[3]); w.z = pk2(y[4], y[5]); w.w = pk2(y[6], y[7]); *(GAS u32x4*)(YB + (size_t)row * D + c) = w; }
         }
     }
 }
@@ -601,12 +633,12 @@
 }
 #define MFMA16(a, b, c) __builtin_amdgcn_mfma_f32_16x16x32_bf16((a), (b), (c), 0, 0, 0)
 
-DI void mlstm_unit(LAS unsigned char* lds, const bf16* QA, const bf16* KA, const bf16* Z, const float* G, float* HA,
+DI void mlstm_unit(LAS unsigned char* lds, const bf16* QA, const bf16* KA, const bf16* Z, const float* G, bf16* HA,
                    int row0, int nchunk, int Tv, int h, int vs, const float* C0, const float* n0, const float* m0p, float* Cout, float* nout, float* mout) {
     int tid_ = threadIdx.x; asm volatile("" : "+v"(tid_));
     const int tid = tid_, lane = tid & 63, W = __builtin_amdgcn_readfirstlane(tid >> 6), g = lane >> 4, li = lane & 15;
     LAS unsigned char* Qs = lds + SC_Q; LAS unsigned char* Ks = lds + SC_K; LAS unsigned char* VT = lds + SC_VT; LAS unsigned char* VW = lds + SC_VW;
-    LAS unsigned char* CTs = lds + SC_CT; LAS unsigned char* Ps = lds + SC_P;
+    LAS unsigned char* CTs = lds + SC_CT; LAS unsigned char* Ps = lds + SC_P; LAS unsigned char* Hs = lds + SC_H;
     f32x4 cacc[2][5];
 #pragma unroll
     for (int di = 0; di < 2; ++di)
@@ -686,7 +718,7 @@
 #pragma unroll
             for (int r = 0; r < 4; ++r) { const int t = 16 * tt + 4 * g + r; const float wi = __shfl(winter, t), en = __shfl(enm, t);
                 const float o2 = a1[2][r] + wi * a2[2][r]; const float qn = __shfl(o2, lane & 48); const float inv = 1.0f / fmaxf(fabsf(qn), en);
-                if (t < Tv) { float* hp = HA + (size_t)(r0 + t) * D + 256 * h + 64 * vs + li; hp[16 * vt0] = (a1[0][r] + wi * a2[0][r]) * inv; hp[16 * vt1] = (a1[1][r] + wi * a2[1][r]) * inv; } }
+                *(LAS unsigned short*)(Hs + t * LVB + (16 * vt0 + li) * 2) = (unsigned short)f2bf((a1[0][r] + wi * a2[0][r]) * inv); *(LAS unsigned short*)(Hs + t * LVB + (16 * vt1 + li) * 2) = (unsigned short)f2bf((a1[1][r] + wi * a2[1][r]) * inv); }
         }
 #pragma unroll
         for (int di = 0; di < 2; ++di)
@@ -702,6 +734,7 @@
                 for (int di = 0; di < 2; ++di) cacc[di][vi] = MFMA16(ak[di], bv, cacc[di][vi]); } }
         m_prev = m_last;
         __syncthreads();
+        { const int rr = tid >> 3, sg = tid & 7; if (rr < Tv) *(GAS u32x4*)(HA + (size_t)(r0 + rr) * D + 256 * h + 64 * vs + 8 * sg) = *(const LAS u32x4*)(Hs + rr * LVB + sg * 16); }
     }
 #undef ML_PREFETCH
 #pragma unroll
@@ -714,11 +747,11 @@
     if (vs == 0 && tid == 0) *mout = m_prev;
 }
 
-DI void hgrn_unit(LAS unsigned char* lds, const bf16* QB, const bf16* KB, const bf16* Z, const float* E1, const float* E2, float* HB,
+DI void hgrn_unit(LAS unsigned char* lds, const bf16* QB, const bf16* KB, const bf16* Z, const float* E1, const float* E2, bf16* HB,
                   int row0, int nchunk, int Tv, int h, int vs, int ci0, const float* S0, float* Sout) {
     int tid_ = threadIdx.x; asm volatile("" : "+v"(tid_));
     const int tid = tid_, lane = tid & 63, W = __builtin_amdgcn_readfirstlane(tid >> 6), g = lane >> 4, li = lane & 15;
-    LAS unsigned char* Qs = lds + HS_Q; LAS unsigned char* Ks = lds + HS_K; LAS unsigned char* VT = lds + HS_VT; LAS unsigned char* STs = lds + HS_ST; LAS unsigned char* Ps = lds + HS_P;
+    LAS unsigned char* Qs = lds + HS_Q; LAS unsigned char* Ks = lds + HS_K; LAS unsigned char* VT = lds + HS_VT; LAS unsigned char* STs = lds + HS_ST; LAS unsigned char* Ps = lds + HS_P; LAS unsigned char* Hs = lds + HS_H;
     f32x4 sacc[4];
 #pragma unroll
     for (int vi = 0; vi < 4; ++vi)
@@ -775,7 +808,7 @@
                 for (int i = 0; i < 2; ++i) o[i] = MFMA16(aq, frag(STs, 16 * (2 * vh + i) + li, LHB, 64 * kk + 16 * g), o[i]); }
 #pragma unroll
             for (int r = 0; r < 4; ++r) { const int t = 16 * tt + 4 * g + r;
-                if (t < Tv) { float* hp = HB + (size_t)(r0 + t) * D + 128 * h + 64 * vs + li; hp[16 * (2 * vh)] = o[0][r]; hp[16 * (2 * vh + 1)] = o[1][r]; } }
+                *(LAS unsigned short*)(Hs + t * LVB + (16 * (2 * vh) + li) * 2) = (unsigned short)f2bf(o[0][r]); *(LAS unsigned short*)(Hs + t * LVB + (16 * (2 * vh + 1) + li) * 2) = (unsigned short)f2bf(o[1][r]); }
         }
 #pragma unroll
         for (int vi = 0; vi < 4; ++vi) sacc[vi] = smid[vi];
@@ -786,6 +819,7 @@
 #pragma unroll
         for (int vi = 0; vi < 4; ++vi) sacc[vi] = sacc[vi] * e2;
         __syncthreads();
+        { const int rr = tid >> 3, sg = tid & 7; if (rr < Tv) *(GAS u32x4*)(HB + (size_t)(r0 + rr) * D + 128 * h + 64 * vs + 8 * sg) = *(const LAS u32x4*)(Hs + rr * LVB + sg * 16); }
     }
 #undef HG_PREFETCH
 #pragma unroll
@@ -798,7 +832,7 @@
     const bf16* Z = (const bf16*)(F.ws + WS_Z);
     const bf16* QA = (const bf16*)(F.ws + WS_QA); const bf16* KA = (const bf16*)(F.ws + WS_KA); const bf16* QB = (const bf16*)(F.ws + WS_QB); const bf16* KB = (const bf16*)(F.ws + WS_KB);
     const float* G = (const float*)(F.ws + WS_G); const float* E1 = (const float*)(F.ws + WS_E1); const float* E2 = (const float*)(F.ws + WS_E2);
-    float* HA = (float*)(F.ws + WS_HA); float* HB = (float*)(F.ws + WS_HB);
+    bf16* HA = (bf16*)(F.ws + WS_HA); bf16* HB = (bf16*)(F.ws + WS_HB);
     for (int u = F.bid; u < 768; u += F.G) {
         int type, idx, sample;
         if (u < 128) { type = 0; idx = u; sample = 0; } else if (u < 256) { type = 1; idx = u - 128; sample = 0; }
@@ -845,24 +879,28 @@
 #endif
 #define IN(k) (lo <= (k) && (k) < hi)
 #define EN(j) ((PH_MASK >> (j)) & 1u)
+#ifndef DUP_MASK
+#define DUP_MASK 0x0u
+#endif
+#define DUP(j) ((int)((DUP_MASK >> (j)) & 1u))
 #define BOTH(k) (IN(k) && IN((k) + 1))
-    if (EN(10) && IN(0)) { p0_prologue(F); if (BOTH(0)) GRID_BAR(); }
+    if (EN(10) && IN(0)) { for (int rep_ = 0; rep_ <= DUP(10); ++rep_) { p0_prologue(F); if (rep_ < DUP(10) || BOTH(0)) GRID_BAR(); } }
     for (int l = 0; l < DEPTH; ++l) {
         const int pb = 1 + NPH_LAYER * l;
         { int t_ = threadIdx.x; asm volatile("" : "+v"(t_)); F.tid = t_; F.lane = t_ & 63; F.wave = __builtin_amdgcn_readfirstlane(t_ >> 6); }
         unsigned char* wl = F.ws + WS_W + (size_t)l * W_LAYER;
         const float* modl = (const float*)(F.ws + WS_MOD) + (size_t)l * 12 * MODW;
-        if (EN(0) && IN(pb + 0)) { norm_phase(F, F.in[11] + (size_t)l * D, modl, 0, D); if (BOTH(pb + 0)) GRID_BAR(); }
-        if (EN(1) && IN(pb + 1)) {
+        if (EN(0) && IN(pb + 0)) { for (int rep_ = 0; rep_ <= DUP(0); ++rep_) { norm_phase(F, F.in[11] + (size_t)l * D, modl, 0, D); if (rep_ < DUP(0) || BOTH(pb + 0)) GRID_BAR(); } }
+        if (EN(1) && IN(pb + 1)) { for (int rep_ = 0; rep_ <= DUP(1); ++rep_) {
             pg8::Gemm gm{(const pg8::bf16_t*)(F.ws + WS_H), (const pg8::bf16_t*)(wl + W_WIN), MP, NINP, D}; pg8::StaticOrder S; S.init(MP, NINP, F.G, F.bid);
             pg8::EpiZ E{(pg8::bf16_t*)(F.ws + WS_Z), (const float*)(F.ws + WS_BIN) + (size_t)l * NINP, (float*)(F.ws + WS_G)};
             pg8::gemm_phase<pg8::EpiZ, pg8::StaticOrder, true, true>(F.lds + RING_OFF, gm, S, E);
-            if (BOTH(pb + 1)) GRID_BAR();
-        }
-        if (EN(2) && IN(pb + 2)) { prep_phase(F, l); if (BOTH(pb + 2)) GRID_BAR(); }
-        if (EN(3) && IN(pb + 3)) { scan_phase(F, l); if (BOTH(pb + 3)) GRID_BAR(); }
-        if (EN(4) && IN(pb + 4)) { headnorm_phase(F, l); if (BOTH(pb + 4)) GRID_BAR(); }
-        if (EN(5) && IN(pb + 5)) {
+            if (rep_ < DUP(1) || BOTH(pb + 1)) GRID_BAR();
+        } }
+        if (EN(2) && IN(pb + 2)) { for (int rep_ = 0; rep_ <= DUP(2); ++rep_) { prep_phase(F, l); if (rep_ < DUP(2) || BOTH(pb + 2)) GRID_BAR(); } }
+        if (EN(3) && IN(pb + 3)) { for (int rep_ = 0; rep_ <= DUP(3); ++rep_) { scan_phase(F, l); if (rep_ < DUP(3) || BOTH(pb + 3)) GRID_BAR(); } }
+        if (EN(4) && IN(pb + 4)) { for (int rep_ = 0; rep_ <= DUP(4); ++rep_) { headnorm_phase(F, l); if (rep_ < DUP(4) || BOTH(pb + 4)) GRID_BAR(); } }
+        if (EN(5) && IN(pb + 5)) { for (int rep_ = 0; rep_ <= DUP(5); ++rep_) {
             { pg8::Gemm gm{(const pg8::bf16_t*)(F.ws + WS_KA), (const pg8::bf16_t*)(wl + W_WBB), MP, D, D}; pg8::StaticOrder S; S.init(MP, D, F.G, F.bid);
               pg8::EpiGateTmp E{(const pg8::bf16_t*)(F.ws + WS_Z) + ZGB, (float*)(F.ws + WS_HA)};
               pg8::gemm_phase<pg8::EpiGateTmp, pg8::StaticOrder, true, true>(F.lds + RING_OFF, gm, S, E); }
@@ -870,27 +908,27 @@
             { pg8::Gemm gm{(const pg8::bf16_t*)(F.ws + WS_QA), (const pg8::bf16_t*)(wl + W_WBA), MP, D, D}; pg8::StaticOrder S; S.init(MP, D, F.G, F.bid);
               pg8::EpiMerge E{(const pg8::bf16_t*)(F.ws + WS_Z) + ZGA, (const float*)(F.ws + WS_HA), (pg8::bf16_t*)(F.ws + WS_QB)};
               pg8::gemm_phase<pg8::EpiMerge, pg8::StaticOrder, true, true>(F.lds + RING_OFF, gm, S, E); }
-            if (BOTH(pb + 5)) GRID_BAR();
-        }
-        if (EN(6) && IN(pb + 6)) {
+            if (rep_ < DUP(5) || BOTH(pb + 5)) GRID_BAR();
+        } }
+        if (EN(6) && IN(pb + 6)) { for (int rep_ = 0; rep_ <= DUP(6); ++rep_) {
             pg8::Gemm gm{(const pg8::bf16_t*)(F.ws + WS_QB), (const pg8::bf16_t*)(wl + W_WO), MP, D, D}; pg8::StaticOrder S; S.init(MP, D, F.G, F.bid);
             pg8::EpiResid E{(float*)(F.ws + WS_X), modl + 2 * D};
             pg8::gemm_phase<pg8::EpiResid, pg8::StaticOrder, true, true>(F.lds + RING_OFF, gm, S, E);
-            if (BOTH(pb + 6)) GRID_BAR();
-        }
-        if (EN(7) && IN(pb + 7)) { norm_phase(F, F.in[12] + (size_t)l * D, modl, 3 * D, 4 * D); if (BOTH(pb + 7)) GRID_BAR(); }
-        if (EN(8) && IN(pb + 8)) {
+            if (rep_ < DUP(6) || BOTH(pb + 6)) GRID_BAR();
+        } }
+        if (EN(7) && IN(pb + 7)) { for (int rep_ = 0; rep_ <= DUP(7); ++rep_) { norm_phase(F, F.in[12] + (size_t)l * D, modl, 3 * D, 4 * D); if (rep_ < DUP(7) || BOTH(pb + 7)) GRID_BAR(); } }
+        if (EN(8) && IN(pb + 8)) { for (int rep_ = 0; rep_ <= DUP(8); ++rep_) {
             pg8::Gemm gm{(const pg8::bf16_t*)(F.ws + WS_H), (const pg8::bf16_t*)(wl + W_WUP), MP, DFF, D}; pg8::StaticOrder S; S.init(MP, DFF, F.G, F.bid);
             pg8::EpiRelu2 E{(pg8::bf16_t*)(F.ws + WS_Z), DFF};
             pg8::gemm_phase<pg8::EpiRelu2, pg8::StaticOrder, true, true>(F.lds + RING_OFF, gm, S, E);
-            if (BOTH(pb + 8)) GRID_BAR();
-        }
-        if (EN(9) && IN(pb + 9)) {
+            if (rep_ < DUP(8) || BOTH(pb + 8)) GRID_BAR();
+        } }
+        if (EN(9) && IN(pb + 9)) { for (int rep_ = 0; rep_ <= DUP(9); ++rep_) {
             pg8::Gemm gm{(const pg8::bf16_t*)(F.ws + WS_Z), (const pg8::bf16_t*)(wl + W_WDN), MP, D, DFF}; pg8::StaticOrder S; S.init(MP, D, F.G, F.bid);
             pg8::EpiResid E{(float*)(F.ws + WS_X), modl + 5 * D};
             pg8::gemm_phase<pg8::EpiResid, pg8::StaticOrder, true, true>(F.lds + RING_OFF, gm, S, E);
-            if (BOTH(pb + 9)) GRID_BAR();
-        }
+            if (rep_ < DUP(9) || BOTH(pb + 9)) GRID_BAR();
+        } }
     }
     if (EN(11) && IN(NPHASES - 1)) final_norm_phase(F);
 #undef IN
```

Measured after the change: 15.43 ms. 5.9% less time.
